# Kernel optimization log

Hardware: AMD Instinct MI355X
Metric: run time of the kernel (lower is better)

## Reference

```python
"""Hybrid parallel-branch decoder: one inference step (prompt group + sample group), DEPTH layers.

Each layer: h = RMSNorm(x); one combined input projection of h is partitioned into
  gated short-conv branch  (h_c, B, C, silu-gate)           width W_CONV
  multi-scale pooling branch (h_p, silu-gate), 4 groups       width W_POOL
  memory cross-attention branch (q, silu-gate), 4 heads       width ATT_WIDTH
  three per-channel merge gates (D_MODEL each, sigmoid).
Each branch output is multiplied by its SiLU gate, projected to D_MODEL, the three
projections are merged with the sigmoid gates, one output projection, residual add.
Final RMSNorm.

Inputs:
  x_prompt     (BATCH, SEQ, D_MODEL)          positions 0..SEQ-1
  x_sample     (DEC_BATCH, DEC_SEQ, D_MODEL)  positions PAST_LEN..PAST_LEN+DEC_SEQ-1
  mem_prompt   (BATCH, N_MEM, D_MODEL)
  cache_mem_k  (DEPTH, DEC_BATCH, N_MEM, ATT_HEADS, ATT_HEAD_DIM)
  cache_mem_v  (DEPTH, DEC_BATCH, N_MEM, ATT_HEADS, ATT_HEAD_DIM)
  state_conv   (DEPTH, DEC_BATCH, CONV_WIDTH-1, W_CONV)   last 2 rows of C*h_c
  state_pool   (DEPTH, DEC_BATCH, POOL_STATE, W_POOL)     last 15 rows of h_p
  weights (stacked over DEPTH where per-layer)
Output tuple:
  (y_prompt        (BATCH, SEQ, D_MODEL),
   y_sample        (DEC_BATCH, DEC_SEQ, D_MODEL),
   new_mem_k_prompt  (DEPTH, BATCH, N_MEM, ATT_HEADS, ATT_HEAD_DIM),
   new_mem_v_prompt  (DEPTH, BATCH, N_MEM, ATT_HEADS, ATT_HEAD_DIM),
   new_conv_prompt   (DEPTH, BATCH, CONV_WIDTH-1, W_CONV),
   new_pool_prompt   (DEPTH, BATCH, POOL_STATE, W_POOL),
   new_conv_sample   (DEPTH, DEC_BATCH, CONV_WIDTH-1, W_CONV),
   new_pool_sample   (DEPTH, DEC_BATCH, POOL_STATE, W_POOL))
"""
import jax, jax.numpy as jnp
from jax import lax
import numpy as np

D_MODEL = 1024
BATCH = 8
SEQ = 2048
DEPTH = 2
DEC_BATCH = 128
DEC_SEQ = 4
PAST_LEN = 16384

N_MEM = 256
ATT_HEADS = 4
ATT_HEAD_DIM = D_MODEL // ATT_HEADS
ATT_WIDTH = ATT_HEADS * ATT_HEAD_DIM
W_CONV = D_MODEL
CONV_WIDTH = 3
W_POOL = D_MODEL
POOL_WINDOWS = (2, 4, 8, 16)
N_POOL_GROUPS = 4
POOL_GROUP = W_POOL // N_POOL_GROUPS
POOL_STATE = 15
EPS = 1e-6
IN_SPLITS = (W_CONV, W_CONV, W_CONV, W_CONV, W_POOL, W_POOL, ATT_WIDTH, ATT_WIDTH, D_MODEL, D_MODEL, D_MODEL)
D_IN = sum(IN_SPLITS)


def rmsnorm(x, g):
    xf = x.astype(jnp.float32)
    y = xf * lax.rsqrt(jnp.mean(xf * xf, axis=-1, keepdims=True) + EPS)
    return (y * g.astype(jnp.float32)).astype(x.dtype)


def mem_keys_values(mem, g, w_kv):
    kv = rmsnorm(mem, g) @ w_kv
    k, v = jnp.split(kv, 2, axis=-1)
    b = mem.shape[0]
    return (k.reshape(b, N_MEM, ATT_HEADS, ATT_HEAD_DIM),
            v.reshape(b, N_MEM, ATT_HEADS, ATT_HEAD_DIM))


def causal_multiscale_pool(p_ext, pos):
    b, l, _ = p_ext.shape
    t = l - POOL_STATE
    pf = p_ext.astype(jnp.float32).reshape(b, l, N_POOL_GROUPS, POOL_GROUP)
    cs = jnp.concatenate([jnp.zeros_like(pf[:, :1]), jnp.cumsum(pf, axis=1)], axis=1)
    end = cs[:, POOL_STATE + 1:]
    means = []
    for g, w in enumerate(POOL_WINDOWS):
        start = cs[:, POOL_STATE + 1 - w: POOL_STATE + 1 - w + t, g]
        cnt = jnp.minimum(pos + 1, w).astype(jnp.float32)[None, :, None]
        means.append((end[:, :, g] - start) / cnt)
    mean = jnp.stack(means, axis=2)
    return mean - pf[:, POOL_STATE:]


def layer(x, mem_k, mem_v, conv_prev, pool_prev, pos,
          norm_g, w_in, conv_w, pool_w, pool_scale, w_br_conv, w_br_pool, w_br_att, w_out):
    b, t, _ = x.shape
    h = rmsnorm(x, norm_g)
    z = h @ w_in
    idx = np.cumsum(IN_SPLITS)[:-1].tolist()
    hc, bc, cc, gc, hp, gp, q, ga, mc, mp, ma = jnp.split(z, idx, axis=-1)

    u = cc * hc
    u_ext = jnp.concatenate([conv_prev.astype(u.dtype), u], axis=1)
    y_conv = conv_w[0] * u_ext[:, 0:t]
    for k in range(1, CONV_WIDTH):
        y_conv = y_conv + conv_w[k] * u_ext[:, k:k + t]
    conv_br = (bc * y_conv * jax.nn.silu(gc)) @ w_br_conv

    p_ext = jnp.concatenate([pool_prev.astype(hp.dtype), hp], axis=1)
    mixed = causal_multiscale_pool(p_ext, pos)
    pooled = jnp.einsum('btgc,gcd->btgd', mixed, pool_w.astype(jnp.float32))
    pooled = pooled.reshape(b, t, W_POOL).astype(x.dtype) * pool_scale
    pool_br = (pooled * jax.nn.silu(gp)) @ w_br_pool

    qh = q.reshape(b, t, ATT_HEADS, ATT_HEAD_DIM)
    s = jnp.einsum('bthd,bmhd->bhtm', qh, mem_k).astype(jnp.float32) * (ATT_HEAD_DIM ** -0.5)
    p = jax.nn.softmax(s, axis=-1).astype(x.dtype)
    o = jnp.einsum('bhtm,bmhd->bthd', p, mem_v).reshape(b, t, ATT_WIDTH)
    att_br = (o * jax.nn.silu(ga)) @ w_br_att

    merged = (jax.nn.sigmoid(mc) * conv_br + jax.nn.sigmoid(mp) * pool_br
              + jax.nn.sigmoid(ma) * att_br)
    x_new = x + merged @ w_out
    return x_new, u_ext[:, -(CONV_WIDTH - 1):], p_ext[:, -POOL_STATE:]


def setup_inputs(seed: int = 0) -> dict:
    key = jax.random.key(seed)
    ks = jax.random.split(key, 24)
    f32 = jnp.float32
    nrm = lambda k, shape, scale: jax.random.normal(k, shape, f32) * scale
    return {
        "x_prompt": nrm(ks[0], (BATCH, SEQ, D_MODEL), 1.0),
        "x_sample": nrm(ks[1], (DEC_BATCH, DEC_SEQ, D_MODEL), 1.0),
        "mem_prompt": nrm(ks[2], (BATCH, N_MEM, D_MODEL), 1.0),
        "cache_mem_k": nrm(ks[3], (DEPTH, DEC_BATCH, N_MEM, ATT_HEADS, ATT_HEAD_DIM), 1.0),
        "cache_mem_v": nrm(ks[4], (DEPTH, DEC_BATCH, N_MEM, ATT_HEADS, ATT_HEAD_DIM), 1.0),
        "state_conv": nrm(ks[5], (DEPTH, DEC_BATCH, CONV_WIDTH - 1, W_CONV), 1.0),
        "state_pool": nrm(ks[6], (DEPTH, DEC_BATCH, POOL_STATE, W_POOL), 1.0),
        "norm_g": 1.0 + nrm(ks[7], (DEPTH, D_MODEL), 0.05),
        "w_in": nrm(ks[8], (DEPTH, D_MODEL, D_IN), D_MODEL ** -0.5),
        "conv_w": nrm(ks[9], (DEPTH, CONV_WIDTH, W_CONV), CONV_WIDTH ** -0.5),
        "pool_w": nrm(ks[10], (DEPTH, N_POOL_GROUPS, POOL_GROUP, POOL_GROUP), POOL_GROUP ** -0.5),
        "pool_scale": 1.0 + nrm(ks[11], (DEPTH, W_POOL), 0.1),
        "mem_norm_g": 1.0 + nrm(ks[12], (DEPTH, D_MODEL), 0.05),
        "w_mem_kv": nrm(ks[13], (DEPTH, D_MODEL, 2 * ATT_WIDTH), D_MODEL ** -0.5),
        "w_br_conv": nrm(ks[14], (DEPTH, W_CONV, D_MODEL), W_CONV ** -0.5),
        "w_br_pool": nrm(ks[15], (DEPTH, W_POOL, D_MODEL), W_POOL ** -0.5),
        "w_br_att": nrm(ks[16], (DEPTH, ATT_WIDTH, D_MODEL), ATT_WIDTH ** -0.5),
        "w_out": nrm(ks[17], (DEPTH, D_MODEL, D_MODEL), D_MODEL ** -0.5),
        "final_norm_g": 1.0 + nrm(ks[18], (D_MODEL,), 0.05),
    }


def reference(x_prompt, x_sample, mem_prompt, cache_mem_k, cache_mem_v, state_conv, state_pool,
              norm_g, w_in, conv_w, pool_w, pool_scale, mem_norm_g, w_mem_kv,
              w_br_conv, w_br_pool, w_br_att, w_out, final_norm_g):
    b_p, t_p, _ = x_prompt.shape
    t_s = x_sample.shape[1]
    pos_p = jnp.arange(t_p, dtype=jnp.int32)
    pos_s = PAST_LEN + jnp.arange(t_s, dtype=jnp.int32)
    xp, xs = x_prompt, x_sample
    mk_p, mv_p, cv_p, pl_p, cv_s, pl_s = [], [], [], [], [], []
    for l in range(DEPTH):
        lw = (norm_g[l], w_in[l], conv_w[l], pool_w[l], pool_scale[l],
              w_br_conv[l], w_br_pool[l], w_br_att[l], w_out[l])
        k_p, v_p = mem_keys_values(mem_prompt, mem_norm_g[l], w_mem_kv[l])
        conv0 = jnp.zeros((b_p, CONV_WIDTH - 1, W_CONV), xp.dtype)
        pool0 = jnp.zeros((b_p, POOL_STATE, W_POOL), xp.dtype)
        xp, c_new, p_new = layer(xp, k_p, v_p, conv0, pool0, pos_p, *lw)
        mk_p.append(k_p); mv_p.append(v_p); cv_p.append(c_new); pl_p.append(p_new)
        xs, c_new_s, p_new_s = layer(xs, cache_mem_k[l], cache_mem_v[l], state_conv[l], state_pool[l],
                                     pos_s, *lw)
        cv_s.append(c_new_s); pl_s.append(p_new_s)
    y_prompt = rmsnorm(xp, final_norm_g)
    y_sample = rmsnorm(xs, final_norm_g)
    return (y_prompt, y_sample, jnp.stack(mk_p), jnp.stack(mv_p), jnp.stack(cv_p), jnp.stack(pl_p),
            jnp.stack(cv_s), jnp.stack(pl_s))
```

## Files before the change

### kernel.hip

```cpp
#include <hip/hip_runtime.h>
#include <cstdio>
#ifndef REP_PH
#define REP_PH 0
#endif
#include <cstdint>

#define LAS __attribute__((address_space(3)))
#define GAS __attribute__((address_space(1)))
typedef unsigned short bf16_t;
typedef short bf16x8 __attribute__((ext_vector_type(8)));
typedef float f32x4 __attribute__((ext_vector_type(4)));
typedef float f32x2 __attribute__((ext_vector_type(2)));
typedef unsigned u32x4 __attribute__((ext_vector_type(4)));
typedef unsigned u32x2 __attribute__((ext_vector_type(2)));

constexpr int DM = 1024;
constexpr int NBATCH = 8, SEQ = 2048, DEPTH = 2, DBATCH = 128, DSEQ = 4;
constexpr int MP = NBATCH * SEQ;
constexpr int MS = DBATCH * DSEQ;
constexpr int MT = MP + MS;
constexpr int NMEM = 256, NHEAD = 4, HDIM = 256;
constexpr int DIN = 11 * DM;
constexpr float EPS = 1e-6f;
constexpr float LOG2E = 1.4426950408889634f;

constexpr size_t MiB = 1u << 20;
constexpr size_t SLOT = 33 * MiB;
constexpr size_t WS_CTL = 0, CTL_ZERO_BYTES = 1 * MiB;
constexpr size_t WS_WIN = 1 * MiB;
constexpr size_t WS_WKV = 45 * MiB;
constexpr size_t WS_WBR = 53 * MiB;
constexpr size_t WS_WO = 65 * MiB;
constexpr size_t WS_PW = 69 * MiB;
constexpr size_t WS_HM = 70 * MiB;
constexpr size_t WS_KB = 78 * MiB;
constexpr size_t WS_VT = 82 * MiB;
constexpr size_t WS_XG = 86 * MiB;
constexpr size_t WS_Z = 119 * MiB;
constexpr size_t WS_PS = WS_Z + 9 * SLOT;
constexpr size_t WS_MIX = WS_PS + SLOT;
constexpr size_t WS_ACONV = WS_MIX + SLOT;
constexpr size_t WS_APOOL = WS_ACONV + SLOT;
constexpr size_t WS_AATT = WS_APOOL + SLOT;
constexpr size_t WS_MRG = WS_AATT + SLOT;
constexpr size_t WS_XNEW = WS_MRG + SLOT;
constexpr size_t WS_END = WS_XNEW + 66 * MiB;
enum ZSlot { Z_U = 0, Z_BS, Z_HP, Z_SGP, Z_Q, Z_SGA, Z_SMC, Z_SMP, Z_SMA };
constexpr int CW_BAR = 4096;
constexpr int CW_RSS = 32768;

constexpr size_t O_YP = 0;
constexpr size_t O_YS = O_YP + (size_t)MP * DM;
constexpr size_t O_MK = O_YS + (size_t)MS * DM;
constexpr size_t O_MV = O_MK + (size_t)DEPTH * NBATCH * NMEM * DM;
constexpr size_t O_CP = O_MV + (size_t)DEPTH * NBATCH * NMEM * DM;
constexpr size_t O_PP = O_CP + (size_t)DEPTH * NBATCH * 2 * DM;
constexpr size_t O_CS = O_PP + (size_t)DEPTH * NBATCH * 15 * DM;
constexpr size_t O_PSM = O_CS + (size_t)DEPTH * DBATCH * 2 * DM;
constexpr size_t O_END = O_PSM + (size_t)DEPTH * DBATCH * 15 * DM;

constexpr int RING_BYTES = 131072;
constexpr int XTRA_OFF = RING_BYTES, XTRA_BYTES = 8192;
constexpr int MISC_OFF = XTRA_OFF + XTRA_BYTES;
constexpr int LDS_BYTES = 147456;
constexpr int NWAVES = 8;

typedef float f32x2_t __attribute__((ext_vector_type(2)));
typedef __bf16 bf16x2_t __attribute__((ext_vector_type(2)));
__device__ __forceinline__ unsigned cvt_pk_bf16(float lo, float hi) { const f32x2_t v = {lo, hi}; const bf16x2_t b = __builtin_convertvector(v, bf16x2_t); return __builtin_bit_cast(unsigned, b); }
__device__ __forceinline__ float bf_lo(unsigned w) { return __uint_as_float(w << 16); }
__device__ __forceinline__ float bf_hi(unsigned w) { return __uint_as_float(w & 0xffff0000u); }
__device__ __forceinline__ u32x4 pack8(f32x4 a, f32x4 b) { u32x4 w; w.x = cvt_pk_bf16(a[0], a[1]); w.y = cvt_pk_bf16(a[2], a[3]); w.z = cvt_pk_bf16(b[0], b[1]); w.w = cvt_pk_bf16(b[2], b[3]); return w; }
__device__ __forceinline__ u32x2 pack4(f32x4 a) { u32x2 w; w.x = cvt_pk_bf16(a[0], a[1]); w.y = cvt_pk_bf16(a[2], a[3]); return w; }
__device__ __forceinline__ void unpack8(u32x4 w, f32x4& a, f32x4& b) { a = (f32x4){bf_lo(w.x), bf_hi(w.x), bf_lo(w.y), bf_hi(w.y)}; b = (f32x4){bf_lo(w.z), bf_hi(w.z), bf_lo(w.w), bf_hi(w.w)}; }
__device__ __forceinline__ float fast_sigmoid(float x) { return __builtin_amdgcn_rcpf(1.0f + __builtin_amdgcn_exp2f(-LOG2E * x)); }
__device__ __forceinline__ f32x4 sigmoid4(f32x4 v) { return (f32x4){fast_sigmoid(v[0]), fast_sigmoid(v[1]), fast_sigmoid(v[2]), fast_sigmoid(v[3])}; }
__device__ __forceinline__ f32x4 silu4(f32x4 v) { return v * sigmoid4(v); }
__device__ __forceinline__ float wave_sum(float v) {
#pragma unroll
    for (int o = 1; o < 64; o <<= 1) v += __shfl_xor(v, o);
    return v;
}
__device__ __forceinline__ float wave_max(float v) {
#pragma unroll
    for (int o = 1; o < 64; o <<= 1) v = fmaxf(v, __shfl_xor(v, o));
    return v;
}
#define LDS_WAIT() asm volatile("s_waitcnt lgkmcnt(0)" ::: "memory")
#define VM_WAIT() asm volatile("s_waitcnt vmcnt(0)" ::: "memory")

namespace pg8 {
constexpr int BM = 256, BK = 64, HALF = 128, HTB = HALF * BK * 2, STAGE_BYTES = 8 * HTB;
__device__ __forceinline__ int lds_byte(int r, int c) { const int st = (r >> 4) * 2 + (c >> 5), rr = r & 15, cc = c & 31, ob = rr * 64 + cc * 2; return st * 1024 + (ob ^ (((ob >> 9) & 1) << 5)); }
__device__ __forceinline__ void stage_rc(int b, int& R, int& C) { const int st = b / 1024, sb = b % 1024, swz = sb ^ (((sb >> 9) & 1) << 5); R = (st >> 1) * 16 + swz / 64; C = (st & 1) * 32 + (swz % 64) / 2; }
__device__ __forceinline__ int perm32(int rho) { const int n = rho >> 4, i = rho & 15; return 8 * (i >> 2) + 4 * n + (i & 3); }

struct Unit { const char* A; const char* B; int kind, pm, pn, aux; };

template <class Epi, class Sched>
__device__ __forceinline__ void gemm_phase(LAS unsigned char* lds, const int K, const int lda, const int ldb, const Sched& S, const Epi& E) {
    int tid = threadIdx.x; asm volatile("" : "+v"(tid));
    const int wid = __builtin_amdgcn_readfirstlane(tid >> 6), lane = tid & 63, wr = wid >> 2, wc = wid & 3, fr = lane & 15, fq = lane >> 4;
    const int nt = K / BK;
    unsigned voffA[2], voffB[2];
#pragma unroll
    for (int i = 0; i < 2; ++i) { int R, C; stage_rc(tid * 16 + i * 8192, R, C); const int Rb = (R & ~31) + perm32(R & 31);
        voffA[i] = (unsigned)(R * lda + C) * 2u; voffB[i] = (unsigned)(Rb * ldb + C) * 2u; }
    const size_t kstep = (size_t)(BK * 2);
    const size_t hstepA = (size_t)HALF * lda * 2, hstepB = (size_t)HALF * ldb * 2;
    const unsigned ldsw = (unsigned)wid * 1024u;
    const int aoff = lds_byte(wr * 64 + fr, fq * 8), boff = lds_byte(wc * 32 + fr, fq * 8);
#define PG8_SA(b, h) (((b) * 2 + (h)) * HTB)
#define PG8_SB(b, h) ((4 + (b) * 2 + (h)) * HTB)
#define PG8_STAGE(bufoff, gbase, voff) do { _Pragma("unroll") for (int _i = 0; _i < 2; ++_i) \
        __builtin_amdgcn_global_load_lds((const unsigned*)((const char*)(gbase) + (voff)[_i]), (LAS unsigned*)(lds + (bufoff) + ldsw + _i * 8192), 16, 0, 0); } while (0)
#define PG8_LDA(dst, b, h) do { _Pragma("unroll") for (int m = 0; m < 4; ++m) _Pragma("unroll") for (int k = 0; k < 2; ++k) dst[m][k] = *(const LAS bf16x8*)(lds + PG8_SA(b, h) + aoff + m * 2048 + k * 1024); } while (0)
#define PG8_LDB(dst, b, h) do { _Pragma("unroll") for (int n = 0; n < 2; ++n) _Pragma("unroll") for (int k = 0; k < 2; ++k) dst[n][k] = *(const LAS bf16x8*)(lds + PG8_SB(b, h) + boff + n * 2048 + k * 1024); } while (0)
#define PG8_MMA(ai, bj, At, Bt) do { __builtin_amdgcn_s_setprio(1); _Pragma("unroll") for (int m = 0; m < 4; ++m) _Pragma("unroll") for (int n = 0; n < 2; ++n) _Pragma("unroll") for (int k = 0; k < 2; ++k) \
        acc[ai][bj][m][n] = __builtin_amdgcn_mfma_f32_16x16x32_bf16(Bt[n][k], At[m][k], acc[ai][bj][m][n], 0, 0, 0); __builtin_amdgcn_s_setprio(0); } while (0)
#define PG8_WAIT_V(n) asm volatile("s_waitcnt vmcnt(" #n ")" ::: "memory")
#define PG8_WAIT_L(n) asm volatile("s_waitcnt lgkmcnt(" #n ")" ::: "memory")
#define PG8_WAIT_VR(rx) do { if ((rx) >= 16) PG8_WAIT_V(24); else if ((rx) >= 8) PG8_WAIT_V(16); else PG8_WAIT_V(8); } while (0)
#define PG8_BAR __builtin_amdgcn_s_barrier()
#define PG8_SCHED __builtin_amdgcn_sched_barrier(0)
    Unit cur, nxt; int ui = 0, relax = 0;
    if (!S.next(0, cur)) return;
    f32x4 acc[2][2][4][2];
#pragma unroll
    for (int a = 0; a < 2; ++a)
#pragma unroll
        for (int b = 0; b < 2; ++b)
#pragma unroll
            for (int m = 0; m < 4; ++m)
#pragma unroll
                for (int n = 0; n < 2; ++n) acc[a][b][m][n] = (f32x4){0.f, 0.f, 0.f, 0.f};
    bf16x8 At[4][2], B0[2][2], B1[2][2];
    const char* cA = cur.A; const char* cB = cur.B;
    E.prefetch(cur, 0, lds, wid, lane);
    PG8_STAGE(PG8_SB(0, 0), cB, voffB); PG8_STAGE(PG8_SB(0, 1), cB + hstepB, voffB); PG8_STAGE(PG8_SA(0, 0), cA, voffA); PG8_STAGE(PG8_SA(0, 1), cA + hstepA, voffA);
    if (wr == 1) PG8_BAR;
    PG8_WAIT_V(2); PG8_BAR;
    PG8_STAGE(PG8_SB(1, 0), cB + kstep, voffB); PG8_STAGE(PG8_SA(1, 0), cA + kstep, voffA); PG8_STAGE(PG8_SB(1, 1), cB + hstepB + kstep, voffB);
    PG8_WAIT_V(6); PG8_BAR;
    for (;;) {
        const bool has_next = S.next(ui + 1, nxt);
        const char* nA = has_next ? nxt.A : cA; const char* nB = has_next ? nxt.B : cB;
#pragma nounroll
        for (int t = 0; t < nt; t += 2) {
            const bool last = (t == nt - 2); const int rx = (t == 0) ? relax : 0;
            const char* a1 = cA + (size_t)(t + 1) * kstep;
            const char* a2 = last ? nA : cA + (size_t)(t + 2) * kstep; const char* b2 = last ? nB : cB + (size_t)(t + 2) * kstep;
            const char* a3 = a2 + kstep; const char* b3 = b2 + kstep;
            PG8_LDB(B0, 0, 0); PG8_LDB(B1, 0, 1); PG8_SCHED; PG8_LDA(At, 0, 0); PG8_STAGE(PG8_SA(1, 1), a1 + hstepA, voffA);
            PG8_WAIT_VR(rx); PG8_WAIT_L(0); PG8_BAR; PG8_MMA(0, 0, At, B0); PG8_MMA(0, 1, At, B1); PG8_BAR; PG8_SCHED;
            PG8_LDA(At, 0, 1); PG8_STAGE(PG8_SB(0, 0), b2, voffB); PG8_STAGE(PG8_SB(0, 1), b2 + hstepB, voffB); PG8_STAGE(PG8_SA(0, 0), a2, voffA);
            PG8_WAIT_VR(rx); PG8_WAIT_L(0); PG8_BAR; PG8_MMA(1, 0, At, B0); PG8_MMA(1, 1, At, B1); PG8_BAR; PG8_SCHED;
            PG8_LDB(B0, 1, 0); PG8_LDB(B1, 1, 1); PG8_SCHED; PG8_LDA(At, 1, 0); PG8_STAGE(PG8_SA(0, 1), a2 + hstepA, voffA);
            PG8_WAIT_V(8); PG8_WAIT_L(0); PG8_BAR; PG8_MMA(0, 0, At, B0); PG8_MMA(0, 1, At, B1); PG8_BAR; PG8_SCHED;
            PG8_LDA(At, 1, 1); PG8_STAGE(PG8_SB(1, 0), b3, voffB); PG8_STAGE(PG8_SB(1, 1), b3 + hstepB, voffB); PG8_STAGE(PG8_SA(1, 0), a3, voffA);
            PG8_WAIT_V(8); PG8_WAIT_L(0); PG8_BAR; PG8_MMA(1, 0, At, B0); PG8_MMA(1, 1, At, B1); PG8_BAR; PG8_SCHED;
        }
        if (wr == 0) PG8_BAR;
        E(acc, cur, wr, wc, fr, fq, lds, ui);
        if (!has_next) break;
        if (!E.keep_acc(cur)) {
#pragma unroll
        for (int a = 0; a < 2; ++a)
#pragma unroll
            for (int b = 0; b < 2; ++b)
#pragma unroll
                for (int m = 0; m < 4; ++m)
#pragma unroll
                    for (int n = 0; n < 2; ++n) acc[a][b][m][n] = (f32x4){0.f, 0.f, 0.f, 0.f};
        }
        relax = E.stores_lb(cur);
        cur = nxt; cA = nA; cB = nB; ++ui;
        E.prefetch(cur, ui, lds, wid, lane);
        if (wr == 1) PG8_BAR;
    }
    PG8_WAIT_V(0);
    PG8_BAR;
#undef PG8_SA
#undef PG8_SB
#undef PG8_STAGE
#undef PG8_LDA
#undef PG8_LDB
#undef PG8_MMA
#undef PG8_WAIT_V
#undef PG8_WAIT_L
#undef PG8_WAIT_VR
#undef PG8_BAR
#undef PG8_SCHED
}
template <int WGM = 8> __device__ __forceinline__ void tile_remap(int L, int nM, int nN, int& pm, int& pn) {
    const int nwg = nM * nN; int wgid = L;
    { const int q = nwg / 8, r = nwg % 8, xcd = wgid % 8, off = wgid / 8; wgid = (xcd < r ? xcd * (q + 1) : r * (q + 1) + (xcd - r) * q) + off; }
    const int nig = WGM * nN, gid = wgid / nig, fm = gid * WGM, gsz = (nM - fm) < WGM ? (nM - fm) : WGM;
    pm = fm + ((wgid % nig) % gsz); pn = (wgid % nig) / gsz;
}
}

#define XB_TMO      128
#define XB_XCNT(j)  (256  + 64 * (j))
#define XB_XSUB(j)  (1280 + 64 * (j))
#define XB_XGEN(j)  (2304 + 64 * (j))
#define XB_TOP      3328
#define XB_TOPGEN   3392
#define XCD_BAR_WORDS 3456
#define XB_SPIN_CAP (1u << 18)
__device__ __forceinline__ unsigned xb_ld(unsigned* p)              { return __hip_atomic_load(p, __ATOMIC_RELAXED, __HIP_MEMORY_SCOPE_AGENT); }
__device__ __forceinline__ unsigned xb_add(unsigned* p, unsigned v) { return __hip_atomic_fetch_add(p, v, __ATOMIC_RELAXED, __HIP_MEMORY_SCOPE_AGENT); }
__device__ __forceinline__ unsigned xb_xcc_id() { return (unsigned)__builtin_amdgcn_s_getreg((3 << 11) | 20) & 0xFu; }
#define XB_SPIN(cond, bar) do { unsigned _sp = 0; while (cond) { __builtin_amdgcn_s_sleep(1); \
    if ((++_sp & 255u) == 0u) { if (xb_ld(&(bar)[XB_TMO])) break; if (_sp > XB_SPIN_CAP) { atomicAdd(&(bar)[XB_TMO], 1u); break; } } } } while (0)
struct XcdBarrier { unsigned* bar; unsigned x; volatile LAS unsigned* st; };
__device__ __forceinline__ XcdBarrier xcd_barrier_post(unsigned* bar, volatile LAS unsigned* st) {
    XcdBarrier b; b.bar = bar; b.x = xb_xcc_id(); b.st = st;
    if (threadIdx.x == 0) (void)xb_add(&bar[XB_XCNT(b.x)], 1u);
    return b;
}
__device__ __forceinline__ void xcd_barrier_complete(unsigned* bar, unsigned x, unsigned& nloc, unsigned& nx) {
    const unsigned G = gridDim.x * gridDim.y * gridDim.z;
    unsigned sum, cnt, mine, sp = 0u;
    for (;;) {
        sum = 0u; cnt = 0u; mine = 0u;
#pragma unroll
        for (unsigned j = 0; j < 16; ++j) { const unsigned c = xb_ld(&bar[XB_XCNT(j)]); sum += c; cnt += (c > 0u) ? 1u : 0u; mine = (j == x) ? c : mine; }
        if (sum == G) break;
        __builtin_amdgcn_s_sleep(1);
        if ((++sp & 255u) == 0u) { if (xb_ld(&bar[XB_TMO])) break; if (sp > XB_SPIN_CAP) { atomicAdd(&bar[XB_TMO], 1u); break; } }
    }
    nloc = mine > 0u ? mine : 1u; nx = cnt > 0u ? cnt : 1u;
}
__device__ __forceinline__ void xcd_barrier(const XcdBarrier& b) {
    asm volatile("s_waitcnt vmcnt(0)" ::: "memory");
    __syncthreads();
    if (threadIdx.x == 0) {
        unsigned* bar = b.bar;
        __builtin_amdgcn_s_waitcnt(0);
        unsigned nloc = b.st[0], nx = b.st[1];
        if (nloc == 0u) { xcd_barrier_complete(bar, b.x, nloc, nx); b.st[0] = nloc; b.st[1] = nx; }
        const unsigned old = xb_add(&bar[XB_XSUB(b.x)], 1u);
        const unsigned gen = old / nloc;
        if (old + 1u == (gen + 1u) * nloc) {
            __builtin_amdgcn_fence(__ATOMIC_RELEASE, "agent");
            asm volatile("s_waitcnt vmcnt(0)" ::: "memory");
            const unsigned og = xb_add(&bar[XB_TOP], 1u);
            const unsigned tg = og / nx;
            if (og + 1u == (tg + 1u) * nx) xb_add(&bar[XB_TOPGEN], 1u);
            else XB_SPIN(xb_ld(&bar[XB_TOPGEN]) == tg, bar);
            __builtin_amdgcn_fence(__ATOMIC_ACQUIRE, "agent");
            xb_add(&bar[XB_XGEN(b.x)], 1u);
            asm volatile("s_waitcnt vmcnt(0)" ::: "memory");
        } else {
            XB_SPIN(xb_ld(&bar[XB_XGEN(b.x)]) == gen, bar);
            __builtin_amdgcn_fence(__ATOMIC_ACQUIRE, "agent");
            asm volatile("s_waitcnt vmcnt(0)" ::: "memory");
        }
    }
    __syncthreads();
}

struct Args { const float* in[19]; float* out; unsigned char* ws; };
enum In { I_XP = 0, I_XS, I_MEM, I_CK, I_CV, I_SCONV, I_SPOOL, I_NG, I_WIN, I_CONVW, I_POOLW, I_PSCALE, I_MNG, I_WKV, I_WBC, I_WBP, I_WBA, I_WOUT, I_FNG };
enum Kind { K_Z = 0, K_KV, K_VT, K_S, K_O, K_POOL, K_BR, K_OUT };

struct Ctx {
    const float* in[19]; float* out; unsigned char* ws;
    LAS unsigned char* lds;
    int tid, lane, wave, G, c, vcu;
    __device__ __forceinline__ bf16_t* z(int slot) const { return (bf16_t*)(ws + WS_Z + (size_t)slot * SLOT); }
    __device__ __forceinline__ float* rss(int i) const { return (float*)(ws + WS_CTL) + CW_RSS + i * 32768; }
};

__device__ __forceinline__ int win_src_col(int np) {
    const int tile = np >> 8, i = np & 255;
    if (tile < 8) return (i < 128) ? (128 * tile + i) : (2 * DM + 128 * tile + (i - 128));
    if (tile < 16) { const int p = tile - 8; return (i < 128) ? (DM + 128 * p + i) : (3 * DM + 128 * p + (i - 128)); }
    return np;
}

__device__ __forceinline__ int gate_dst_row(int sel, int c) {
    const int t = c >> 6, wc = (c >> 4) & 3, fq = (c >> 2) & 3, j = c & 3;
    const int bj = (sel == 0 || sel == 3) ? 1 : 0, n = (sel == 0 || sel == 2) ? 1 : 0;
    return 256 * (28 + t) + 128 * bj + 32 * wc + 8 * fq + 4 * n + j;
}
template <bool SCALE = false, bool GATE = false>
__device__ __forceinline__ void p0_transpose_item(const float* W, int ldw, int srccol0, int k0, bf16_t* WT, int ldt, int dstrow0, LAS float* scr, int lane, const float* gk = nullptr, int gsel = 0) {
    f32x4 wv[8];
#pragma unroll
    for (int i = 0; i < 8; ++i) wv[i] = *(const f32x4*)(W + (size_t)(k0 + 8 * i + (lane >> 3)) * ldw + srccol0 + 4 * (lane & 7));
    if constexpr (SCALE) { float gv[8];
#pragma unroll
        for (int i = 0; i < 8; ++i) gv[i] = gk[k0 + 8 * i + (lane >> 3)];
#pragma unroll
        for (int i = 0; i < 8; ++i) wv[i] *= gv[i]; }
#pragma unroll
    for (int i = 0; i < 8; ++i)
#pragma unroll
        for (int e = 0; e < 4; ++e) scr[(8 * i + (lane >> 3)) * 33 + 4 * (lane & 7) + e] = wv[i][e];
    LDS_WAIT(); asm volatile("" ::: "memory");
    const int c = lane & 7;
#pragma unroll
    for (int j = 0; j < 4; ++j) { const int n = (lane >> 3) + 8 * j; const LAS float* s = scr + (8 * c) * 33 + n;
        u32x4 o; o.x = cvt_pk_bf16(s[0 * 33], s[1 * 33]); o.y = cvt_pk_bf16(s[2 * 33], s[3 * 33]); o.z = cvt_pk_bf16(s[4 * 33], s[5 * 33]); o.w = cvt_pk_bf16(s[6 * 33], s[7 * 33]);
        const int drow = GATE ? gate_dst_row(gsel, dstrow0 + n) : dstrow0 + n;
        *(u32x4*)(WT + (size_t)drow * ldt + k0 + 8 * c) = o; }
    LDS_WAIT(); asm volatile("" ::: "memory");
}

constexpr int XI_LATE = 16 * (DIN / 32) + 16 * 64;
constexpr int XI_IN = 16 * (DIN / 32), XI_KV = 16 * 64, XI_BR = 16 * 32, XI_PWG = 4 * 8, XI_PER_LAYER = XI_IN + XI_KV + 4 * XI_BR + 4 * XI_PWG;
__device__ __forceinline__ void convert_weights(const Ctx& F, int item0, int item1, int gw, int NGW) {
    LAS float* scr = (LAS float*)(F.lds + F.wave * 16384);
    int lane = F.lane; asm volatile("" : "+v"(lane));
    gw = __builtin_amdgcn_readfirstlane(gw); asm volatile("" : "+s"(gw));
    constexpr int I_IN = XI_IN, I_KV = XI_KV, I_BR = XI_BR, I_PWG = XI_PWG, PER_LAYER = XI_PER_LAYER;
    struct XItem { const float* W; bf16_t* WT; const float* gk; int ldw, ldt, dstrow0, gsel; };
    auto decode = [&](int it, XItem& X) -> bool {
        if (it >= item1) return false;
        const int l = it / PER_LAYER; int r = it % PER_LAYER;
        X.gk = nullptr; X.gsel = -1; X.ldt = DM;
        if (r < I_IN) { const int kb = r / (DIN / 32), nb = r % (DIN / 32); const float* Wl = F.in[I_WIN] + (size_t)l * DM * DIN + (size_t)(64 * kb) * DIN;
            X.ldw = DIN; X.gk = F.in[I_NG] + (size_t)l * DM + 64 * kb; X.WT = (bf16_t*)(F.ws + WS_WIN) + (size_t)l * DIN * DM + 64 * kb;
            if (nb >= 7168 / 32) { const int sc = 32 * nb - 7168; X.W = Wl + 32 * nb; X.dstrow0 = sc & 1023; X.gsel = sc >> 10; }
            else { X.W = Wl + win_src_col(32 * nb); X.dstrow0 = 32 * nb; }
            return true; }
        r -= I_IN;
        if (r < I_KV) { const int kb = r / 64, nb = r % 64; X.ldw = 2048; X.W = F.in[I_WKV] + (size_t)l * DM * 2048 + (size_t)(64 * kb) * 2048 + 32 * nb; X.WT = (bf16_t*)(F.ws + WS_WKV) + (size_t)l * 2048 * DM + 64 * kb; X.dstrow0 = 32 * nb; return true; }
        r -= I_KV;
        if (r < 4 * I_BR) { const int wsel = r / I_BR, rr = r % I_BR, kb = rr / 32, nb = rr % 32; X.ldw = DM;
            const float* Wb; bf16_t* Tb;
            if (wsel == 0) { Wb = F.in[I_WBC]; Tb = (bf16_t*)(F.ws + WS_WBR) + ((size_t)l * 3 + 0) * DM * DM; }
            else if (wsel == 1) { Wb = F.in[I_WBP]; Tb = (bf16_t*)(F.ws + WS_WBR) + ((size_t)l * 3 + 1) * DM * DM; }
            else if (wsel == 2) { Wb = F.in[I_WBA]; Tb = (bf16_t*)(F.ws + WS_WBR) + ((size_t)l * 3 + 2) * DM * DM; }
            else { Wb = F.in[I_WOUT]; Tb = (bf16_t*)(F.ws + WS_WO) + (size_t)l * DM * DM; }
            X.W = Wb + (size_t)l * DM * DM + (size_t)(64 * kb) * DM + 32 * nb; X.WT = Tb + 64 * kb; X.dstrow0 = 32 * nb; return true; }
        r -= 4 * I_BR;
        { const int g = r / I_PWG, rr = r % I_PWG, kb = rr / 8, nb = rr % 8;
          X.ldw = 256; X.ldt = 256; X.W = F.in[I_POOLW] + ((size_t)l * 4 + g) * 256 * 256 + (size_t)(64 * kb) * 256 + 32 * nb; X.WT = (bf16_t*)(F.ws + WS_PW) + ((size_t)l * 4 + g) * 256 * 256 + 64 * kb; X.dstrow0 = 32 * nb; }
        return true;
    };
    auto xload = [&](const XItem& X, f32x4 (&wv)[8], float (&gv)[8]) {
#pragma unroll
        for (int i = 0; i < 8; ++i) wv[i] = *(const f32x4*)(X.W + (size_t)(8 * i + (lane >> 3)) * X.ldw + 4 * (lane & 7));
#pragma unroll
        for (int i = 0; i < 8; ++i) gv[i] = X.gk ? X.gk[8 * i + (lane >> 3)] : 1.0f;
    };
    auto xfinish = [&](const XItem& X, const f32x4 (&wv)[8], const float (&gv)[8]) {
#pragma unroll
        for (int i = 0; i < 8; ++i)
#pragma unroll
            for (int e = 0; e < 4; ++e) scr[(8 * i + (lane >> 3)) * 33 + 4 * (lane & 7) + e] = wv[i][e] * gv[i];
        LDS_WAIT(); asm volatile("" ::: "memory");
        const int c = lane & 7;
#pragma unroll
        for (int j = 0; j < 4; ++j) { const int n = (lane >> 3) + 8 * j; const LAS float* s = scr + (8 * c) * 33 + n;
            u32x4 o; o.x = cvt_pk_bf16(s[0 * 33], s[1 * 33]); o.y = cvt_pk_bf16(s[2 * 33], s[3 * 33]); o.z = cvt_pk_bf16(s[4 * 33], s[5 * 33]); o.w = cvt_pk_bf16(s[6 * 33], s[7 * 33]);
            const int drow = (X.gsel >= 0) ? gate_dst_row(X.gsel, X.dstrow0 + n) : X.dstrow0 + n;
            *(u32x4*)(X.WT + (size_t)drow * X.ldt + 8 * c) = o; }
        LDS_WAIT(); asm volatile("" ::: "memory");
    };
    {
        XItem cur, nxt; f32x4 wv[8], wn[8]; float gv[8], gn[8];
        int it = item0 + gw; bool has = decode(it, cur);
        if (has) xload(cur, wv, gv);
        while (has) {
            it += NGW;
            const bool hn = decode(it, nxt);
            if (hn) xload(nxt, wn, gn);
            __builtin_amdgcn_sched_barrier(0);
            xfinish(cur, wv, gv);
            cur = nxt; has = hn;
#pragma unroll
            for (int i = 0; i < 8; ++i) { wv[i] = wn[i]; gv[i] = gn[i]; }
        }
    }
}

__device__ __forceinline__ void p0_prologue(const Ctx& F) {
    LAS float* scr = (LAS float*)(F.lds + F.wave * 16384);
    const int gw = F.vcu * NWAVES + F.wave, NGW = F.G * NWAVES, lane = F.lane;
    convert_weights(F, 0, XI_PER_LAYER, gw, NGW);
#pragma nounroll
    for (int l = 1; l < DEPTH; ++l) convert_weights(F, l * XI_PER_LAYER + XI_LATE, (l + 1) * XI_PER_LAYER, gw, NGW);
    {
        float* rss0 = F.rss(0);
        for (int m0 = 4 * gw; m0 < MT; m0 += 4 * NGW) {
            f32x4 v[4][4];
#pragma unroll
            for (int r = 0; r < 4; ++r) { const int m = m0 + r;
                const f32x4* xr = (const f32x4*)((m < MP) ? F.in[I_XP] + (size_t)m * DM : F.in[I_XS] + (size_t)(m - MP) * DM) + lane;
#pragma unroll
                for (int j = 0; j < 4; ++j) v[r][j] = xr[64 * j]; }
#pragma unroll
            for (int r = 0; r < 4; ++r) { const int m = m0 + r; float s = 0.f;
#pragma unroll
                for (int j = 0; j < 4; ++j) s += (v[r][j].x * v[r][j].x + v[r][j].y * v[r][j].y) + (v[r][j].z * v[r][j].z + v[r][j].w * v[r][j].w);
                s = wave_sum(s);
                if (lane == 0) rss0[m] = s;
                u32x2* o8 = (u32x2*)((bf16_t*)(F.ws + WS_XG) + (size_t)m * DM) + lane;
#pragma unroll
                for (int j = 0; j < 4; ++j) { const f32x4 y = v[r][j]; u32x2 w; w.x = cvt_pk_bf16(y.x, y.y); w.y = cvt_pk_bf16(y.z, y.w); o8[64 * j] = w; } }
        }
    }
    for (int m = gw; m < NBATCH * NMEM; m += NGW) {
        const f32x4* xr = (const f32x4*)(F.in[I_MEM] + (size_t)m * DM) + lane;
        f32x4 v[4], g0[4], g1[4]; float s = 0.f;
#pragma unroll
        for (int j = 0; j < 4; ++j) { v[j] = xr[64 * j]; g0[j] = ((const f32x4*)F.in[I_MNG] + lane)[64 * j]; g1[j] = ((const f32x4*)(F.in[I_MNG] + DM) + lane)[64 * j]; }
#pragma unroll
        for (int j = 0; j < 4; ++j) s += (v[j].x * v[j].x + v[j].y * v[j].y) + (v[j].z * v[j].z + v[j].w * v[j].w);
        const float rstd = rsqrtf(wave_sum(s) * (1.f / DM) + EPS);
        u32x2* o0 = (u32x2*)((bf16_t*)(F.ws + WS_HM) + (size_t)m * DM) + lane;
        u32x2* o1 = (u32x2*)((bf16_t*)(F.ws + WS_HM) + ((size_t)NBATCH * NMEM + m) * DM) + lane;
#pragma unroll
        for (int j = 0; j < 4; ++j) { const f32x4 y0 = v[j] * rstd * g0[j], y1 = v[j] * rstd * g1[j]; u32x2 w;
            w.x = cvt_pk_bf16(y0.x, y0.y); w.y = cvt_pk_bf16(y0.z, y0.w); o0[64 * j] = w; w.x = cvt_pk_bf16(y1.x, y1.y); w.y = cvt_pk_bf16(y1.z, y1.w); o1[64 * j] = w; }
    }
    {
        const size_t n4 = (size_t)DEPTH * DBATCH * 11 * (DM / 4), st = (size_t)F.G * 512;
        for (size_t i0 = (size_t)F.vcu * 512 + F.tid; i0 < n4; i0 += 4 * st) {
            f32x4 v[4];
#pragma unroll
            for (int q = 0; q < 4; ++q) { const size_t i = i0 + q * st; if (i < n4) { const size_t c4 = i % (DM / 4), rowi = i / (DM / 4), k = rowi % 11, lb = rowi / 11; v[q] = ((const f32x4*)F.in[I_SPOOL])[(lb * 15 + 4 + k) * (DM / 4) + c4]; } }
#pragma unroll
            for (int q = 0; q < 4; ++q) { const size_t i = i0 + q * st; if (i < n4) { const size_t c4 = i % (DM / 4), rowi = i / (DM / 4), k = rowi % 11, lb = rowi / 11; ((f32x4*)(F.out + O_PSM))[(lb * 15 + k) * (DM / 4) + c4] = v[q]; } }
        }
    }
}

constexpr size_t TILEB = (size_t)256 * DM * 2;
struct SchedP1 {
    int G, c; const char *XG, *WinT, *HM, *WkvT;
    __device__ __forceinline__ bool next(int i, pg8::Unit& u) const {
        const int L0 = i * G + c;
        if (L0 >= 3000) return false;
        const int L = (L0 < 96) ? 2904 + L0 : L0 - 96;
        if (L < 2904) { int pm, pn; pg8::tile_remap<6>(L, 66, 44, pm, pn); pn = 43 - pn;        u.kind = K_Z; u.pm = pm; u.pn = pn; u.aux = 0; u.A = XG + (size_t)pm * TILEB; u.B = WinT + (size_t)pn * TILEB; return true; }
        if (L < 2968) { const int t = L - 2904; u.kind = K_KV; u.pm = t >> 3; u.pn = t & 7; u.aux = 0; u.A = HM + (size_t)u.pm * TILEB; u.B = WkvT + (size_t)u.pn * TILEB; return true; }
        if (L < 3000) { const int t = L - 2968; u.kind = K_VT; u.pm = t >> 3; u.pn = t & 7; u.aux = 0; u.A = WkvT + (size_t)(4 + u.pm) * TILEB; u.B = HM + (size_t)u.pn * TILEB; return true; }
        return false;
    }
};
struct SchedP2 {
    int G, c; const char *Q, *KB, *PS, *VT, *MIX, *PwT;
    __device__ __forceinline__ bool next(int i, pg8::Unit& u) const {
        const int r = i / 3, ph = i - 3 * r, L = r * G + c; if (L >= 256) return false;
        const int b = L & 7, idx = L >> 3, j = idx & 7, h = idx >> 3;
        if (ph == 1) { u.kind = K_POOL; u.pm = L >> 2; u.pn = L & 3; u.aux = 0;
            u.A = MIX + ((size_t)u.pm * 256 * DM + 256 * u.pn) * 2; u.B = PwT + (size_t)u.pn * 256 * 256 * 2; return true; }
        u.pm = b * 8 + j; u.pn = h; u.aux = 0;
        if (ph == 0) { u.kind = K_S; u.A = Q + ((size_t)u.pm * 256 * DM + 256 * h) * 2; u.B = KB + ((size_t)(b * NHEAD + h) * NMEM * HDIM) * 2; }
        else { u.kind = K_O; u.A = PS + ((size_t)u.pm * 256 * DM + 256 * h) * 2; u.B = VT + ((size_t)b * DM * 256 + (size_t)256 * h * 256) * 2; }
        return true;
    }
};
struct SchedP3 {
    int G, c; const char *AC, *Wbr;
    __device__ __forceinline__ bool next(int i, pg8::Unit& u) const {
        const int tr = i / 3, br = i - 3 * tr, L = tr * G + c; if (L >= 256) return false;
        int pm, pn; pg8::tile_remap(L, 64, 4, pm, pn); u.kind = K_BR; u.pm = pm; u.pn = pn; u.aux = br;
        u.A = AC + (size_t)br * SLOT + (size_t)pm * TILEB; u.B = Wbr + ((size_t)br * DM + 256 * pn) * DM * 2; return true;
    }
};
struct SchedP4 {
    int G, c; const char *MRG, *Wo;
    __device__ __forceinline__ bool next(int i, pg8::Unit& u) const {
        const int L = i * G + c; if (L >= 256) return false;
        int pm, pn; pg8::tile_remap(L, 64, 4, pm, pn); u.kind = K_OUT; u.pm = pm; u.pn = pn; u.aux = 0;
        u.A = MRG + (size_t)pm * TILEB; u.B = Wo + (size_t)pn * TILEB; return true;
    }
};

#define GP(T, base, off) ((T*)((char*)(base) + (unsigned)(off)))
#define GPC(T, base, off) ((const T*)((const char*)(base) + (unsigned)(off)))
template <int PH> struct Epi {
    __device__ __forceinline__ bool keep_acc(const pg8::Unit& u) const { return PH == 4 && u.aux < 2; }
    Ctx F; int l; int rep = 0;
    __device__ __forceinline__ int stores_lb(const pg8::Unit& u) const {
        if constexpr (PH == 1) { if (u.kind == K_Z) return (u.pn < 16) ? 8 : ((u.pm >= 64 && u.pn >= 24 && u.pn < 32) ? 0 : 16); return 16; }
        return 0;
    }
    __device__ __forceinline__ void prefetch(const pg8::Unit& u, int ui, LAS unsigned char* lds, int wid, int lane) const {
        if constexpr (PH == 1) {
            if (u.kind == K_Z && wid == 0) {
                const float* rss = F.rss(l) + u.pm * 256 + lane;
#pragma unroll
                for (int i = 0; i < 4; ++i) __builtin_amdgcn_global_load_lds((const unsigned*)(rss + 64 * i), (LAS unsigned*)(lds + XTRA_OFF + (ui & 1) * 1024 + i * 256), 4, 0, 0);
            }
        }
    }
    __device__ __forceinline__ void operator()(f32x4 (&acc)[2][2][4][2], const pg8::Unit& u, int wr, int wc, int fr, int fq, LAS unsigned char* lds, int ui) const {
        unsigned rl = (unsigned)(wr * 64 + fr), cl = (unsigned)(wc * 32 + 8 * fq);
        asm volatile("" : "+v"(rl), "+v"(cl));
        const unsigned lo2 = (rl * DM + cl) * 2u, lo4 = (rl * DM + cl) * 4u;
        constexpr unsigned RS2 = 16u * DM * 2u, AS2 = 128u * DM * 2u, RS4 = 16u * DM * 4u, AS4 = 128u * DM * 4u;
        if constexpr (PH == 1) {
            if (u.kind == K_Z) {
                const unsigned row0 = (unsigned)u.pm * 256u + rl;
                float rsv[2][4];
                const LAS float* rsl = (const LAS float*)(lds + XTRA_OFF + (ui & 1) * 1024);
#pragma unroll
                for (int ai = 0; ai < 2; ++ai)
#pragma unroll
                    for (int m = 0; m < 4; ++m) rsv[ai][m] = rsl[rl + 128 * ai + 16 * m];
#pragma unroll
                for (int ai = 0; ai < 2; ++ai)
#pragma unroll
                    for (int m = 0; m < 4; ++m) rsv[ai][m] = rsqrtf(rsv[ai][m] * (1.f / DM) + EPS);
                if (u.pn < 8) {
                    const int p = u.pn;
                    char* dst = (char*)(F.z(Z_U) + (size_t)u.pm * 256 * DM + 128 * p);
#pragma unroll
                    for (int ai = 0; ai < 2; ++ai)
#pragma unroll
                        for (int m = 0; m < 4; ++m) {
                            const float rs2 = rsv[ai][m] * rsv[ai][m];
                            const f32x4 o0 = acc[ai][0][m][0] * acc[ai][1][m][0] * rs2, o1 = acc[ai][0][m][1] * acc[ai][1][m][1] * rs2;
                            *GP(u32x4, dst, lo2 + ai * AS2 + m * RS2) = pack8(o0, o1);
                            const unsigned row = row0 + 128 * ai + 16 * m; unsigned oo = 0xffffffffu;
                            if (row < (unsigned)MP) { const unsigned t = row & (SEQ - 1); if (t >= SEQ - 2) oo = (unsigned)(O_CP + (((size_t)l * NBATCH + (row >> 11)) * 2 + (t - (SEQ - 2))) * DM); }
                            else { const unsigned rs_ = row - MP, t = rs_ & 3; if (t >= 2) oo = (unsigned)(O_CS + (((size_t)l * DBATCH + (rs_ >> 2)) * 2 + (t - 2)) * DM); }
                            if (oo != 0xffffffffu) { oo = (oo + 128 * p + cl) * 4u; *GP(f32x4, F.out, oo) = o0; *GP(f32x4, F.out, oo + 16) = o1; }
                            asm volatile("" ::: "memory");
                        }
                } else if (u.pn < 16) {
                    const int p = u.pn - 8;
                    char* dst = (char*)(F.z(Z_BS) + (size_t)u.pm * 256 * DM + 128 * p);
#pragma unroll
                    for (int ai = 0; ai < 2; ++ai)
#pragma unroll
                        for (int m = 0; m < 4; ++m) {
                            const float rs2 = rsv[ai][m] * rsv[ai][m], nrs = -LOG2E * rsv[ai][m];
                            f32x4 o[2];
#pragma unroll
                            for (int n = 0; n < 2; ++n)
#pragma unroll
                                for (int j = 0; j < 4; ++j) { const float g = acc[ai][1][m][n][j]; o[n][j] = (acc[ai][0][m][n][j] * g * rs2) * __builtin_amdgcn_rcpf(1.0f + __builtin_amdgcn_exp2f(g * nrs)); }
                            *GP(u32x4, dst, lo2 + ai * AS2 + m * RS2) = pack8(o[0], o[1]);
                            asm volatile("" ::: "memory");
                        }
                } else if (u.pn >= 28) {
                    char* dc = (char*)(F.z(Z_SMC) + (size_t)u.pm * 256 * DM + 64 * (u.pn - 28));
                    const unsigned odd = (cl >> 3) & 1u, lom = rl * (DM * 2u) + (cl & ~8u);
                    const unsigned o0 = lom + odd * (unsigned)SLOT, o1 = lom + (1u - odd) * (unsigned)(3 * SLOT);
#pragma unroll
                    for (int ai = 0; ai < 2; ++ai)
#pragma unroll
                        for (int m = 0; m < 4; ++m) {
                            const float rs = rsv[ai][m], nrs = -LOG2E * rs;
                            f32x4 r1, r2, ga, sg;
#pragma unroll
                            for (int j = 0; j < 4; ++j) {
                                const float ec = 1.0f + __builtin_amdgcn_exp2f(fminf(acc[ai][0][m][0][j] * nrs, 60.f)), ep = 1.0f + __builtin_amdgcn_exp2f(fminf(acc[ai][0][m][1][j] * nrs, 60.f));
                                const float ea = 1.0f + __builtin_amdgcn_exp2f(fminf(acc[ai][1][m][0][j] * nrs, 60.f)), zs = acc[ai][1][m][1][j];
                                const float ip = __builtin_amdgcn_rcpf(ep); ga[j] = __builtin_amdgcn_rcpf(ea);
                                r1[j] = ep * __builtin_amdgcn_rcpf(ec); r2[j] = ea * ip; sg[j] = (zs * rs) * __builtin_amdgcn_rcpf(1.0f + __builtin_amdgcn_exp2f(zs * nrs)); }
                            const u32x2 p1 = pack4(r1), p2 = pack4(r2), pa = pack4(ga), ps = pack4(sg);
                            const auto s0 = __builtin_amdgcn_permlane16_swap(p1.x, p2.x, false, false), s1 = __builtin_amdgcn_permlane16_swap(p1.y, p2.y, false, false);
                            const auto s2 = __builtin_amdgcn_permlane16_swap(pa.x, ps.x, false, false), s3 = __builtin_amdgcn_permlane16_swap(pa.y, ps.y, false, false);
                            *GP(u32x4, dc, o0 + ai * AS2 + m * RS2) = (u32x4){s0[0], s1[0], s0[1], s1[1]};
                            *GP(u32x4, dc - SLOT, o1 + ai * AS2 + m * RS2) = (u32x4){s2[0], s3[0], s2[1], s3[1]};
                            asm volatile("" ::: "memory");
                        }
                } else {
                    const int slot = Z_HP + ((u.pn - 16) >> 2), cb = 256 * ((u.pn - 16) & 3);
                    char* dst = (char*)(F.z(slot) + (size_t)u.pm * 256 * DM + cb);
                    if (slot == Z_HP) {
#pragma unroll
                        for (int ai = 0; ai < 2; ++ai)
#pragma unroll
                            for (int m = 0; m < 4; ++m) {
                                const float rs = rsv[ai][m];
                                const unsigned row = row0 + 128 * ai + 16 * m; unsigned oo = 0xffffffffu;
                                if (row < (unsigned)MP) { const unsigned t = row & (SEQ - 1); if (t >= SEQ - 15) oo = (unsigned)(O_PP + (((size_t)l * NBATCH + (row >> 11)) * 15 + (t - (SEQ - 15))) * DM); }
                                else { const unsigned rs_ = row - MP; oo = (unsigned)(O_PSM + (((size_t)l * DBATCH + (rs_ >> 2)) * 15 + 11 + (rs_ & 3)) * DM); }
                                if (oo != 0xffffffffu) oo = (oo + cb + cl) * 4u;
#pragma unroll
                                for (int bj = 0; bj < 2; ++bj) {
                                    const f32x4 v0 = acc[ai][bj][m][0] * rs, v1 = acc[ai][bj][m][1] * rs;
                                    if (oo != 0xffffffffu) { *GP(f32x4, F.out, oo + 512 * bj) = v0; *GP(f32x4, F.out, oo + 512 * bj + 16) = v1; }
                                    *GP(u32x4, dst, lo2 + ai * AS2 + m * RS2 + 256 * bj) = pack8(v0, v1);
                                }
                                asm volatile("" ::: "memory");
                            }
                    } else if (slot == Z_Q) {
#pragma unroll
                        for (int ai = 0; ai < 2; ++ai)
#pragma unroll
                            for (int m = 0; m < 4; ++m) {
                                const float rs = rsv[ai][m] * 0.0625f;
#pragma unroll
                                for (int bj = 0; bj < 2; ++bj) *GP(u32x4, dst, lo2 + ai * AS2 + m * RS2 + 256 * bj) = pack8(acc[ai][bj][m][0] * rs, acc[ai][bj][m][1] * rs);
                                asm volatile("" ::: "memory");
                            }
                    } else {
#pragma unroll
                        for (int ai = 0; ai < 2; ++ai)
#pragma unroll
                            for (int m = 0; m < 4; ++m) {
                                const float rs = rsv[ai][m], nrs = -LOG2E * rs;
#pragma unroll
                                for (int bj = 0; bj < 2; ++bj) { f32x4 o[2];
#pragma unroll
                                    for (int n = 0; n < 2; ++n)
#pragma unroll
                                        for (int j = 0; j < 4; ++j) { const float a = acc[ai][bj][m][n][j]; o[n][j] = (a * rs) * __builtin_amdgcn_rcpf(1.0f + __builtin_amdgcn_exp2f(a * nrs)); }
                                    *GP(u32x4, dst, lo2 + ai * AS2 + m * RS2 + 256 * bj) = pack8(o[0], o[1]); }
                                asm volatile("" ::: "memory");
                            }
                    }
                }
            } else if (u.kind == K_KV) {
                const bool isK = u.pn < 4; const int cb = 256 * (u.pn & 3);
                char* od = (char*)(F.out + (isK ? O_MK : O_MV) + ((size_t)l * NBATCH + u.pm) * NMEM * DM + cb);
                char* kb = (char*)((bf16_t*)(F.ws + WS_KB) + ((size_t)u.pm * NHEAD + (u.pn & 3)) * NMEM * HDIM);
                const unsigned lok = (rl * 256u + cl) * 2u;
#pragma unroll
                for (int ai = 0; ai < 2; ++ai)
#pragma unroll
                    for (int m = 0; m < 4; ++m) {
#pragma unroll
                        for (int bj = 0; bj < 2; ++bj) {
                            *GP(f32x4, od, lo4 + ai * AS4 + m * RS4 + 512 * bj) = acc[ai][bj][m][0]; *GP(f32x4, od, lo4 + ai * AS4 + m * RS4 + 512 * bj + 16) = acc[ai][bj][m][1];
                            if (isK) *GP(u32x4, kb, lok + (128 * ai + 16 * m) * 512u + 256 * bj) = pack8(acc[ai][bj][m][0], acc[ai][bj][m][1]);
                        }
                        asm volatile("" ::: "memory");
                    }
            } else {
                char* dst = (char*)((bf16_t*)(F.ws + WS_VT) + ((size_t)u.pn * DM + 256 * u.pm) * 256);
                const unsigned lo = (rl * 256u + cl) * 2u;
#pragma unroll
                for (int ai = 0; ai < 2; ++ai)
#pragma unroll
                    for (int m = 0; m < 4; ++m) {
#pragma unroll
                        for (int bj = 0; bj < 2; ++bj) *GP(u32x4, dst, lo + (128 * ai + 16 * m) * 512u + 256 * bj) = pack8(acc[ai][bj][m][0], acc[ai][bj][m][1]);
                        asm volatile("" ::: "memory");
                    }
            }
        }
        if constexpr (PH == 3) { if (u.kind == K_S) {
            LAS f32x2* X = (LAS f32x2*)(lds + XTRA_OFF);
            float mw[2][4];
#pragma unroll
            for (int ai = 0; ai < 2; ++ai)
#pragma unroll
                for (int m = 0; m < 4; ++m) {
                    float mx = -3.0e38f;
#pragma unroll
                    for (int bj = 0; bj < 2; ++bj)
#pragma unroll
                        for (int n = 0; n < 2; ++n) { acc[ai][bj][m][n] = acc[ai][bj][m][n] * LOG2E; const f32x4 x = acc[ai][bj][m][n]; mx = fmaxf(mx, fmaxf(fmaxf(x[0], x[1]), fmaxf(x[2], x[3]))); }
                    mx = fmaxf(mx, __shfl_xor(mx, 16)); mx = fmaxf(mx, __shfl_xor(mx, 32));
                    float sm = 0.f;
#pragma unroll
                    for (int bj = 0; bj < 2; ++bj)
#pragma unroll
                        for (int n = 0; n < 2; ++n) { f32x4 x = acc[ai][bj][m][n];
#pragma unroll
                            for (int j = 0; j < 4; ++j) x[j] = __builtin_amdgcn_exp2f(x[j] - mx);
                            acc[ai][bj][m][n] = x; sm += (x[0] + x[1]) + (x[2] + x[3]); }
                    sm += __shfl_xor(sm, 16); sm += __shfl_xor(sm, 32);
                    mw[ai][m] = mx;
                    if (fq == 0) X[(rl + 128 * ai + 16 * m) * 4 + wc] = (f32x2){mx, sm};
                    asm volatile("" ::: "memory");
                }
            LDS_WAIT(); __builtin_amdgcn_s_barrier(); asm volatile("" ::: "memory");
            char* dst = (char*)((bf16_t*)(F.ws + WS_PS) + (size_t)u.pm * 256 * DM + 256 * u.pn);
#pragma unroll
            for (int ai = 0; ai < 2; ++ai)
#pragma unroll
                for (int m = 0; m < 4; ++m) {
                    const unsigned r = rl + 128 * ai + 16 * m;
                    const f32x2 p0 = X[r * 4 + 0], p1 = X[r * 4 + 1], p2 = X[r * 4 + 2], p3 = X[r * 4 + 3];
                    const float M = fmaxf(fmaxf(p0.x, p1.x), fmaxf(p2.x, p3.x));
                    const float Ls = p0.y * __builtin_amdgcn_exp2f(p0.x - M) + p1.y * __builtin_amdgcn_exp2f(p1.x - M) + p2.y * __builtin_amdgcn_exp2f(p2.x - M) + p3.y * __builtin_amdgcn_exp2f(p3.x - M);
                    const float f = __builtin_amdgcn_exp2f(mw[ai][m] - M) * __builtin_amdgcn_rcpf(Ls);
#pragma unroll
                    for (int bj = 0; bj < 2; ++bj) *GP(u32x4, dst, lo2 + ai * AS2 + m * RS2 + 256 * bj) = pack8(acc[ai][bj][m][0] * f, acc[ai][bj][m][1] * f);
                    asm volatile("" ::: "memory");
                }
            asm volatile("s_waitcnt vmcnt(0) lgkmcnt(0)" ::: "memory"); __builtin_amdgcn_s_barrier(); asm volatile("" ::: "memory");
        } else {
            const size_t tb = (size_t)u.pm * 256 * DM + 256 * u.pn;
            if (u.kind == K_O) {
                const char* g = (const char*)(F.z(Z_SGA) + tb); char* dst = (char*)((bf16_t*)(F.ws + WS_AATT) + tb);
                u32x4 gw[2][4][2];
#pragma unroll
                for (int ai = 0; ai < 2; ++ai)
#pragma unroll
                    for (int m = 0; m < 4; ++m)
#pragma unroll
                        for (int bj = 0; bj < 2; ++bj) gw[ai][m][bj] = *GPC(u32x4, g, lo2 + ai * AS2 + m * RS2 + 256 * bj);
#pragma unroll
                for (int ai = 0; ai < 2; ++ai) {
#pragma unroll
                    for (int m = 0; m < 4; ++m)
#pragma unroll
                        for (int bj = 0; bj < 2; ++bj) { f32x4 g0, g1; unpack8(gw[ai][m][bj], g0, g1);
                            *GP(u32x4, dst, lo2 + ai * AS2 + m * RS2 + 256 * bj) = pack8(acc[ai][bj][m][0] * g0, acc[ai][bj][m][1] * g1); }
                    asm volatile("" ::: "memory");
                }
            } else {
                const char* g = (const char*)(F.z(Z_SGP) + tb); char* dst = (char*)((bf16_t*)(F.ws + WS_APOOL) + tb);
                const char* ps = (const char*)(F.in[I_PSCALE] + (size_t)l * DM + 256 * u.pn);
                f32x4 sc[2][2];
#pragma unroll
                for (int bj = 0; bj < 2; ++bj) { sc[bj][0] = *GPC(f32x4, ps, (cl + 128 * bj) * 4u); sc[bj][1] = *GPC(f32x4, ps, (cl + 128 * bj) * 4u + 16); }
                u32x4 gw[2][4][2];
#pragma unroll
                for (int ai = 0; ai < 2; ++ai)
#pragma unroll
                    for (int m = 0; m < 4; ++m)
#pragma unroll
                        for (int bj = 0; bj < 2; ++bj) gw[ai][m][bj] = *GPC(u32x4, g, lo2 + ai * AS2 + m * RS2 + 256 * bj);
#pragma unroll
                for (int ai = 0; ai < 2; ++ai) {
#pragma unroll
                    for (int m = 0; m < 4; ++m)
#pragma unroll
                        for (int bj = 0; bj < 2; ++bj) { f32x4 g0, g1; unpack8(gw[ai][m][bj], g0, g1);
                            *GP(u32x4, dst, lo2 + ai * AS2 + m * RS2 + 256 * bj) = pack8(acc[ai][bj][m][0] * sc[bj][0] * g0, acc[ai][bj][m][1] * sc[bj][1] * g1); }
                    asm volatile("" ::: "memory");
                }
            }
        } }
        if constexpr (PH == 4) {
            const size_t tb = (size_t)u.pm * 256 * DM + 256 * u.pn;
            const char* g = (const char*)(F.z(Z_SMC) + tb) + (size_t)u.aux * SLOT; char* dst = (char*)((bf16_t*)(F.ws + WS_MRG) + tb);
            u32x4 gw[2][4][2];
#pragma unroll
            for (int ai = 0; ai < 2; ++ai)
#pragma unroll
                for (int m = 0; m < 4; ++m)
#pragma unroll
                    for (int bj = 0; bj < 2; ++bj) gw[ai][m][bj] = *GPC(u32x4, g + (ai * AS2 + m * RS2), lo2 + 256 * bj);
            if (u.aux < 2) {
#pragma unroll
                for (int ai = 0; ai < 2; ++ai)
#pragma unroll
                    for (int m = 0; m < 4; ++m) {
#pragma unroll
                        for (int bj = 0; bj < 2; ++bj) { f32x4 g0, g1; u32x4 w = gw[ai][m][bj]; asm volatile("" : "+v"(w));
                            unpack8(w, g0, g1); acc[ai][bj][m][0] *= g0; acc[ai][bj][m][1] *= g1; }
                    }
            } else {
#pragma unroll
                for (int ai = 0; ai < 2; ++ai) {
#pragma unroll
                    for (int m = 0; m < 4; ++m)
#pragma unroll
                        for (int bj = 0; bj < 2; ++bj) { f32x4 g0, g1; unpack8(gw[ai][m][bj], g0, g1);
                            *GP(u32x4, dst, lo2 + ai * AS2 + m * RS2 + 256 * bj) = pack8(acc[ai][bj][m][0] * g0, acc[ai][bj][m][1] * g1); }
                    asm volatile("" ::: "memory");
                }
            }
        }
        if constexpr (PH == 5) {
            const size_t tb = (size_t)u.pm * 256 * DM + 256 * u.pn;
            constexpr bool first = false; const bool last = (l + 1 == DEPTH);
            const char* xo = first ? (const char*)(((u.pm < 64) ? F.in[I_XP] : F.in[I_XS] - (size_t)MP * DM) + tb) : (const char*)((const bf16_t*)(F.ws + WS_XG) + tb);
            char* xn = (char*)(F.out + tb);
            char* xg = (char*)((bf16_t*)(F.ws + WS_XG) + tb);
            float* rss = F.rss(l + 1) + u.pm * 256;
#define OUT_ROWS(ai, m, X0, X1) do { float ss = 0.f; \
                _Pragma("unroll") for (int bj = 0; bj < 2; ++bj) { const unsigned o = lo4 + (ai) * AS4 + (m) * RS4 + 512 * bj; \
                    const f32x4 v0 = X0[bj] + acc[ai][bj][m][0], v1 = X1[bj] + acc[ai][bj][m][1]; \
                    ss += (v0[0] * v0[0] + v0[1] * v0[1]) + (v0[2] * v0[2] + v0[3] * v0[3]) + (v1[0] * v1[0] + v1[1] * v1[1]) + (v1[2] * v1[2] + v1[3] * v1[3]); \
                    if (last) { *GP(f32x4, xn, o) = v0; *GP(f32x4, xn, o + 16) = v1; } \
                    else *GP(u32x4, xg, lo2 + (ai) * AS2 + (m) * RS2 + 256 * bj) = pack8(v0, v1); } \
                ss += __shfl_xor(ss, 16); ss += __shfl_xor(ss, 32); \
                if (fq == 0 && rep == 0) __hip_atomic_fetch_add(GP(float, rss, (rl + 128 * (ai) + 16 * (m)) * 4u), ss, __ATOMIC_RELAXED, __HIP_MEMORY_SCOPE_AGENT); } while (0)
            if (first) {
#pragma unroll
                for (int ai = 0; ai < 2; ++ai)
#pragma unroll
                  for (int mh = 0; mh < 2; ++mh) {
                    f32x4 xv[2][2][2];
#pragma unroll
                    for (int mm = 0; mm < 2; ++mm)
#pragma unroll
                        for (int bj = 0; bj < 2; ++bj) { const unsigned o = lo4 + ai * AS4 + (2 * mh + mm) * RS4 + 512 * bj; xv[mm][0][bj] = *GPC(f32x4, xo, o); xv[mm][1][bj] = *GPC(f32x4, xo, o + 16); }
#pragma unroll
                    for (int mm = 0; mm < 2; ++mm) OUT_ROWS(ai, 2 * mh + mm, xv[mm][0], xv[mm][1]);
                    asm volatile("" ::: "memory");
                  }
            } else {
#pragma unroll
                for (int ai = 0; ai < 2; ++ai) {
                    u32x4 xw[4][2];
#pragma unroll
                    for (int m = 0; m < 4; ++m)
#pragma unroll
                        for (int bj = 0; bj < 2; ++bj) xw[m][bj] = *GPC(u32x4, xo, lo2 + ai * AS2 + m * RS2 + 256 * bj);
#pragma unroll
                    for (int m = 0; m < 4; ++m) { f32x4 x0[2], x1[2];
#pragma unroll
                        for (int bj = 0; bj < 2; ++bj) unpack8(xw[m][bj], x0[bj], x1[bj]);
                        OUT_ROWS(ai, m, x0, x1); }
                    asm volatile("" ::: "memory");
                }
            }
#undef OUT_ROWS
        }
    }
};

__device__ __forceinline__ void satt_item(const Ctx& F0, int l, int b, int h) {
    Ctx F = F0; asm volatile("" : "+v"(F.tid)); F.lane = F.tid & 63;
    LAS float* S = (LAS float*)(F.lds + XTRA_OFF);
    LAS float* O = (LAS float*)(F.lds);
    const int lane = F.lane, w = F.wave;
    const size_t cbase = (((size_t)l * DBATCH + b) * NMEM + 32 * w) * DM + 256 * h + 4 * lane;
    const float* Kb = F.in[I_CK] + cbase; const float* Vb = F.in[I_CV] + cbase;
    f32x4 kv[32];
#pragma unroll
    for (int mi = 0; mi < 32; ++mi) kv[mi] = __builtin_nontemporal_load((const f32x4*)(Kb + (size_t)mi * DM));
    f32x4 q[4];
#pragma unroll
    for (int t = 0; t < 4; ++t) { const u32x2 v = *(const u32x2*)(F.z(Z_Q) + (size_t)(MP + 4 * b + t) * DM + 256 * h + 4 * lane); q[t] = (f32x4){bf_lo(v.x), bf_hi(v.x), bf_lo(v.y), bf_hi(v.y)}; }
    const bool hi5 = (lane & 32) != 0, hi4 = (lane & 16) != 0;
#pragma unroll
    for (int mi = 0; mi < 32; ++mi) {
        float d[4];
#pragma unroll
        for (int t = 0; t < 4; ++t) d[t] = (q[t][0] * kv[mi][0] + q[t][1] * kv[mi][1]) + (q[t][2] * kv[mi][2] + q[t][3] * kv[mi][3]);
        const float s0 = hi5 ? d[0] : d[2], k0 = hi5 ? d[2] : d[0], s1 = hi5 ? d[1] : d[3], k1 = hi5 ? d[3] : d[1];
        const float e0 = k0 + __shfl_xor(s0, 32), e1 = k1 + __shfl_xor(s1, 32);
        const float sx = hi4 ? e0 : e1, kx = hi4 ? e1 : e0;
        float f = kx + __shfl_xor(sx, 16);
        f += __builtin_bit_cast(float, __builtin_amdgcn_update_dpp(0, __builtin_bit_cast(int, f), 0xB1, 0xf, 0xf, false));
        f += __builtin_bit_cast(float, __builtin_amdgcn_update_dpp(0, __builtin_bit_cast(int, f), 0x4E, 0xf, 0xf, false));
        f += __builtin_bit_cast(float, __builtin_amdgcn_update_dpp(0, __builtin_bit_cast(int, f), 0x141, 0xf, 0xf, false));
        f += __builtin_bit_cast(float, __builtin_amdgcn_update_dpp(0, __builtin_bit_cast(int, f), 0x140, 0xf, 0xf, false));
        if ((lane & 15) == 0) S[(32 * w + mi) * 4 + (lane >> 4)] = f;
    }
    f32x4 vv[32];
#pragma unroll
    for (int mi = 0; mi < 32; ++mi) vv[mi] = __builtin_nontemporal_load((const f32x4*)(Vb + (size_t)mi * DM));
    __syncthreads();
    if (w < 4) {
        float s[4]; float mx = -3.0e38f;
#pragma unroll
        for (int i = 0; i < 4; ++i) { s[i] = S[(lane + 64 * i) * 4 + w] * LOG2E; mx = fmaxf(mx, s[i]); }
        mx = wave_max(mx); float sm = 0.f;
#pragma unroll
        for (int i = 0; i < 4; ++i) { s[i] = __builtin_amdgcn_exp2f(s[i] - mx); sm += s[i]; }
        sm = wave_sum(sm); const float inv = 1.0f / sm;
#pragma unroll
        for (int i = 0; i < 4; ++i) S[(lane + 64 * i) * 4 + w] = s[i] * inv;
    }
    __syncthreads();
    f32x4 o[4];
#pragma unroll
    for (int t = 0; t < 4; ++t) o[t] = (f32x4){0.f, 0.f, 0.f, 0.f};
#pragma unroll
    for (int mi = 0; mi < 32; ++mi) {
        const f32x4 p = *(const LAS f32x4*)(S + (32 * w + mi) * 4);
#pragma unroll
        for (int t = 0; t < 4; ++t) o[t] += vv[mi] * p[t];
    }
#pragma unroll
    for (int t = 0; t < 4; ++t) *(LAS f32x4*)(O + (w * 4 + t) * 256 + 4 * lane) = o[t];
    __syncthreads();
    if (F.tid < 128) {
        const int t = F.tid >> 5, c8 = (F.tid & 31) * 8;
        f32x4 a0 = (f32x4){0.f, 0.f, 0.f, 0.f}, a1 = a0;
#pragma unroll
        for (int ww = 0; ww < 8; ++ww) { a0 += *(const LAS f32x4*)(O + (ww * 4 + t) * 256 + c8); a1 += *(const LAS f32x4*)(O + (ww * 4 + t) * 256 + c8 + 4); }
        const size_t off = (size_t)(MP + 4 * b + t) * DM + 256 * h + c8;
        f32x4 g0, g1; unpack8(*(const u32x4*)(F.z(Z_SGA) + off), g0, g1);
        *(u32x4*)((bf16_t*)(F.ws + WS_AATT) + off) = pack8(a0 * g0, a1 * g1);
    }
    __syncthreads();
}

#define SATT_BASE(item) ((((size_t)l * DBATCH + ((item) >> 2)) * NMEM + 32 * w) * DM + 256 * ((item) & 3))
#define SATT_LOAD(buf, ptr) do { _Pragma("unroll") for (int mi = 0; mi < 16; ++mi) buf[mi] = __builtin_nontemporal_load((const f32x4*)((const char*)((ptr) + (size_t)mi * DM) + loff)); } while (0)
template <bool HAS_NEXT> __device__ __forceinline__ void satt_body(const Ctx& F, int l, int it, int nx, f32x4 (&A)[16], f32x4 (&B)[16], unsigned loff) {
    LAS float* S = (LAS float*)(F.lds + XTRA_OFF);
    LAS float* O = (LAS float*)(F.lds);
    const int lane = F.lane, w = F.wave;
    const bool hi5 = (lane & 32) != 0, hi4 = (lane & 16) != 0;
    const int b = it >> 2, h = it & 3;
    const size_t cb = SATT_BASE(it), cn = SATT_BASE(nx);
    f32x4 q[4];
#pragma unroll
    for (int t = 0; t < 4; ++t) { const u32x2 v = *(const u32x2*)(F.z(Z_Q) + (size_t)(MP + 4 * b + t) * DM + 256 * h + 4 * lane); q[t] = (f32x4){bf_lo(v.x), bf_hi(v.x), bf_lo(v.y), bf_hi(v.y)}; }
#define SATT_QK(buf, m0) do { _Pragma("unroll") for (int mi = 0; mi < 16; ++mi) { float d[4]; \
        _Pragma("unroll") for (int t = 0; t < 4; ++t) d[t] = (q[t][0] * buf[mi][0] + q[t][1] * buf[mi][1]) + (q[t][2] * buf[mi][2] + q[t][3] * buf[mi][3]); \
        const float s0 = hi5 ? d[0] : d[2], k0 = hi5 ? d[2] : d[0], s1 = hi5 ? d[1] : d[3], k1 = hi5 ? d[3] : d[1]; \
        const float e0 = k0 + __shfl_xor(s0, 32), e1 = k1 + __shfl_xor(s1, 32); \
        const float sx = hi4 ? e0 : e1, kx = hi4 ? e1 : e0; \
        float f = kx + __shfl_xor(sx, 16); \
        f += __builtin_bit_cast(float, __builtin_amdgcn_update_dpp(0, __builtin_bit_cast(int, f), 0xB1, 0xf, 0xf, false)); \
        f += __builtin_bit_cast(float, __builtin_amdgcn_update_dpp(0, __builtin_bit_cast(int, f), 0x4E, 0xf, 0xf, false)); \
        f += __builtin_bit_cast(float, __builtin_amdgcn_update_dpp(0, __builtin_bit_cast(int, f), 0x141, 0xf, 0xf, false)); \
        f += __builtin_bit_cast(float, __builtin_amdgcn_update_dpp(0, __builtin_bit_cast(int, f), 0x140, 0xf, 0xf, false)); \
        if ((lane & 15) == 0) S[(32 * w + (m0) + mi) * 4 + (lane >> 4)] = f; } } while (0)
#define SATT_PV(buf, m0) do { _Pragma("unroll") for (int mi = 0; mi < 16; ++mi) { const f32x4 p = *(const LAS f32x4*)(S + (32 * w + (m0) + mi) * 4); \
        _Pragma("unroll") for (int t = 0; t < 4; ++t) o[t] += buf[mi] * p[t]; } } while (0)
    __builtin_amdgcn_sched_barrier(0);
    SATT_QK(A, 0);
    __builtin_amdgcn_sched_barrier(0);
    SATT_LOAD(A, F.in[I_CV] + cb);
    __builtin_amdgcn_sched_barrier(0);
    SATT_QK(B, 16);
    __builtin_amdgcn_sched_barrier(0);
    SATT_LOAD(B, F.in[I_CV] + cb + (size_t)16 * DM);
    __builtin_amdgcn_sched_barrier(0);
    __syncthreads();
    if (w < 4) {
        float s[4]; float mx = -3.0e38f;
#pragma unroll
        for (int i = 0; i < 4; ++i) { s[i] = S[(lane + 64 * i) * 4 + w] * LOG2E; mx = fmaxf(mx, s[i]); }
        mx = wave_max(mx); float sm = 0.f;
#pragma unroll
        for (int i = 0; i < 4; ++i) { s[i] = __builtin_amdgcn_exp2f(s[i] - mx); sm += s[i]; }
        sm = wave_sum(sm); const float inv = 1.0f / sm;
#pragma unroll
        for (int i = 0; i < 4; ++i) S[(lane + 64 * i) * 4 + w] = s[i] * inv;
    }
    __syncthreads();
    f32x4 o[4];
#pragma unroll
    for (int t = 0; t < 4; ++t) o[t] = (f32x4){0.f, 0.f, 0.f, 0.f};
    SATT_PV(A, 0);
    __builtin_amdgcn_sched_barrier(0);
    if constexpr (HAS_NEXT) SATT_LOAD(A, F.in[I_CK] + cn);
    __builtin_amdgcn_sched_barrier(0);
    SATT_PV(B, 16);
    __builtin_amdgcn_sched_barrier(0);
    if constexpr (HAS_NEXT) SATT_LOAD(B, F.in[I_CK] + cn + (size_t)16 * DM);
    __builtin_amdgcn_sched_barrier(0);
#pragma unroll
    for (int t = 0; t < 4; ++t) *(LAS f32x4*)(O + (w * 4 + t) * 256 + 4 * lane) = o[t];
    __syncthreads();
    if (F.tid < 128) {
        const int t = F.tid >> 5, c8 = (F.tid & 31) * 8;
        f32x4 a0 = (f32x4){0.f, 0.f, 0.f, 0.f}, a1 = a0;
#pragma unroll
        for (int ww = 0; ww < 8; ++ww) { a0 += *(const LAS f32x4*)(O + (ww * 4 + t) * 256 + c8); a1 += *(const LAS f32x4*)(O + (ww * 4 + t) * 256 + c8 + 4); }
        const size_t off = (size_t)(MP + 4 * b + t) * DM + 256 * h + c8;
        f32x4 g0, g1; unpack8(*(const u32x4*)(F.z(Z_SGA) + off), g0, g1);
        *(u32x4*)((bf16_t*)(F.ws + WS_AATT) + off) = pack8(a0 * g0, a1 * g1);
    }
    __syncthreads();
#undef SATT_QK
#undef SATT_PV
}
__device__ __forceinline__ void satt_pair(const Ctx& F0, int l, int it0, int it1) {
    Ctx F = F0; asm volatile("" : "+v"(F.tid)); F.lane = F.tid & 63;
    const int w = F.wave;
    unsigned loff = (unsigned)F.lane * 16u; asm volatile("" : "+v"(loff));
    f32x4 A[16], B[16];
    { const size_t cb = SATT_BASE(it0); SATT_LOAD(A, F.in[I_CK] + cb); SATT_LOAD(B, F.in[I_CK] + cb + (size_t)16 * DM); }
    satt_body<true>(F, l, it0, it1, A, B, loff);
    satt_body<false>(F, l, it1, it1, A, B, loff);
}
#undef SATT_BASE
#undef SATT_LOAD
__device__ __forceinline__ void satt_stream(const Ctx& F, int l) {
    int it = F.c;
#pragma nounroll
    for (; it + F.G < 512; it += 2 * F.G) satt_pair(F, l, it, it + F.G);
    if (it < 512) satt_item(F, l, it >> 2, it & 3);
}

struct V8 { f32x4 a, b; };
__device__ __forceinline__ V8 v8_zero() { V8 r; r.a = (f32x4){0.f, 0.f, 0.f, 0.f}; r.b = r.a; return r; }
__device__ __forceinline__ V8 ld_bf8(const bf16_t* p) { V8 r; unpack8(*(const u32x4*)p, r.a, r.b); return r; }
__device__ __forceinline__ V8 ld_f8(const float* p) { V8 r; r.a = *(const f32x4*)p; r.b = *(const f32x4*)(p + 4); return r; }
template <int W, bool PROMPT> __device__ __forceinline__ void cm_task(const Ctx& F, int l, int rq, int c0) {
    const bf16_t* U = F.z(Z_U) + c0; const bf16_t* BS = F.z(Z_BS) + c0; const bf16_t* HP = F.z(Z_HP) + c0;
    bf16_t* AC = (bf16_t*)(F.ws + WS_ACONV) + c0; bf16_t* MX = (bf16_t*)(F.ws + WS_MIX) + c0;
    const int r0 = 4 * rq, t0 = r0 & (SEQ - 1), b = rq - MP / 4;
    const f32x4 z4 = (f32x4){0.f, 0.f, 0.f, 0.f};
    u32x4 uw[6], bw[4], xw[W + 3];
    V8 us[2];
    const float* sp = F.in[I_SPOOL] + ((size_t)l * DBATCH + b) * 15 * DM + c0;
    if constexpr (PROMPT) {
#pragma unroll
        for (int j = 0; j < 6; ++j) { const int row = (j >= 2 || t0 != 0) ? r0 - 2 + j : r0; uw[j] = *(const u32x4*)(U + (size_t)row * DM); }
#pragma unroll
        for (int j = 0; j < W + 3; ++j) { const int row = (t0 - (W - 1) + j >= 0) ? r0 - (W - 1) + j : r0; xw[j] = *(const u32x4*)(HP + (size_t)row * DM); }
    } else {
        const float* sc = F.in[I_SCONV] + ((size_t)l * DBATCH + b) * 2 * DM + c0;
#pragma unroll
        for (int j = 0; j < 2; ++j) us[j] = ld_f8(sc + j * DM);
#pragma unroll
        for (int j = 2; j < 6; ++j) uw[j] = *(const u32x4*)(U + (size_t)(r0 - 2 + j) * DM);
#pragma unroll
        for (int j = 0; j < W + 3; ++j) { constexpr int dummy = 0; (void)dummy; const int e = 16 - W + j;
            if (e >= 15) xw[j] = *(const u32x4*)(HP + (size_t)(r0 + e - 15) * DM); }
    }
    V8 tpre[8];
    if constexpr (!PROMPT) {
#pragma unroll
        for (int i = 0; i < 8; ++i) if (i < W - 1) tpre[i] = ld_f8(sp + (size_t)(16 - W + i) * DM);
    }
#pragma unroll
    for (int k = 0; k < 4; ++k) bw[k] = *(const u32x4*)(BS + (size_t)(r0 + k) * DM);
    const float* cw = F.in[I_CONVW] + (size_t)l * 3 * DM + c0;
    const V8 w0 = ld_f8(cw), w1 = ld_f8(cw + DM), w2 = ld_f8(cw + 2 * DM);
    {
        V8 u[6];
#pragma unroll
        for (int j = 0; j < 6; ++j) {
            if (PROMPT || j >= 2) { unpack8(uw[j], u[j].a, u[j].b); if (PROMPT && j < 2 && t0 == 0) { u[j].a = z4; u[j].b = z4; } }
            else u[j] = us[j];
        }
#pragma unroll
        for (int k = 0; k < 4; ++k) {
            V8 bs; unpack8(bw[k], bs.a, bs.b);
            const f32x4 y0 = w0.a * u[k].a + w1.a * u[k + 1].a + w2.a * u[k + 2].a, y1 = w0.b * u[k].b + w1.b * u[k + 1].b + w2.b * u[k + 2].b;
            *(u32x4*)(AC + (size_t)(r0 + k) * DM) = pack8(bs.a * y0, bs.b * y1);
        }
    }
    {
        auto gettok = [&](int j) -> V8 { V8 v; unpack8(xw[j], v.a, v.b); return v; };
        V8 s = v8_zero(), x0 = s, x1 = s, x2 = s;
        if constexpr (PROMPT) {
#pragma unroll
            for (int j = 0; j < W; ++j) { V8 v = gettok(j); if (j < W - 1 && t0 - (W - 1) + j < 0) { v.a = z4; v.b = z4; }
                s.a += v.a; s.b += v.b; if (j == 0) x0 = v; if (j == 1) x1 = v; if (j == 2) x2 = v; }
            if (W == 2) x2 = gettok(2);
        } else {
            constexpr int NS = W - 1;
#pragma unroll
            for (int j0 = 0; j0 < NS; j0 += 8) {
                V8 t[8];
#pragma unroll
                for (int i = 0; i < 8; ++i) if (j0 + i < NS) { if (j0 == 0) t[i] = tpre[i]; else t[i] = ld_f8(sp + (size_t)(16 - W + j0 + i) * DM); }
#pragma unroll
                for (int i = 0; i < 8; ++i) if (j0 + i < NS) { const int j = j0 + i; s.a += t[i].a; s.b += t[i].b; if (j == 0) x0 = t[i]; if (j == 1) x1 = t[i]; if (j == 2) x2 = t[i]; }
            }
            { const V8 v = gettok(W - 1); s.a += v.a; s.b += v.b; if (W - 1 == 1) x1 = v; if (W - 1 == 2) x2 = v; }
            if (W == 2) x2 = gettok(2);
        }
#pragma unroll
        for (int k = 0; k < 4; ++k) {
            const V8 tk = gettok(W - 1 + k);
            const int cnt = PROMPT ? ((t0 + k + 1 < W) ? (t0 + k + 1) : W) : W;
            const float inv = 1.0f / (float)cnt;
            *(u32x4*)(MX + (size_t)(r0 + k) * DM) = pack8(s.a * inv - tk.a, s.b * inv - tk.b);
            if (k < 3) { const V8 xo = (k == 0) ? x0 : (k == 1 ? x1 : x2), xn = gettok(W + k); s.a += xn.a - xo.a; s.b += xn.b - xo.b; }
        }
    }
}

template <int K> __device__ __forceinline__ f32x4 small_tile(const Ctx& F, const bf16_t* A, int lda, const bf16_t* Bt, int ldb, int lane) {
    constexpr int KS = K / 8 / 32;
    const int fr = lane & 15, fq = lane >> 4, w = F.wave;
    const bf16_t* ap = A + (size_t)fr * lda + w * (K / 8) + 8 * fq;
    const bf16_t* bp = Bt + (size_t)fr * ldb + w * (K / 8) + 8 * fq;
    bf16x8 a[4][KS], b[2][KS];
#pragma unroll
    for (int ks = 0; ks < KS; ++ks) {
#pragma unroll
        for (int cg = 0; cg < 2; ++cg) b[cg][ks] = *(const bf16x8*)(bp + (size_t)(16 * cg) * ldb + 32 * ks);
#pragma unroll
        for (int rg = 0; rg < 4; ++rg) a[rg][ks] = *(const bf16x8*)(ap + (size_t)(16 * rg) * lda + 32 * ks);
    }
    __builtin_amdgcn_sched_barrier(0);
    LAS f32x4* P = (LAS f32x4*)F.lds;
#pragma unroll
    for (int rg = 0; rg < 4; ++rg)
#pragma unroll
        for (int cg = 0; cg < 2; ++cg) {
            f32x4 acc = (f32x4){0.f, 0.f, 0.f, 0.f};
#pragma unroll
            for (int ks = 0; ks < KS; ++ks) acc = __builtin_amdgcn_mfma_f32_16x16x32_bf16(b[cg][ks], a[rg][ks], acc, 0, 0, 0);
            P[(w * 8 + rg * 2 + cg) * 64 + lane] = acc;
        }
    __syncthreads();
    f32x4 s = P[(0 * 8 + w) * 64 + lane];
#pragma unroll
    for (int ww = 1; ww < 8; ++ww) s += P[(ww * 8 + w) * 64 + lane];
    __syncthreads();
    return s;
}
__device__ __forceinline__ f32x4 ld_bf4(const bf16_t* p) { const u32x2 v = *(const u32x2*)p; return (f32x4){bf_lo(v.x), bf_hi(v.x), bf_lo(v.y), bf_hi(v.y)}; }
__device__ __forceinline__ void st_bf4(bf16_t* p, f32x4 v) { u32x2 w; w.x = cvt_pk_bf16(v[0], v[1]); w.y = cvt_pk_bf16(v[2], v[3]); *(u32x2*)p = w; }
#define SMALL_IDS() int lane = F.lane; asm volatile("" : "+v"(lane)); const int fr = lane & 15, fq = lane >> 4; \
    const int r0 = MP + 64 * (t >> 5), n0 = 32 * (t & 31), row = r0 + 16 * (F.wave >> 1) + fr, col = n0 + 16 * (F.wave & 1) + 4 * fq; \
    const size_t off = (size_t)row * DM + col
__device__ __forceinline__ void small_pool(const Ctx& F, int l) {
    for (int t = F.c; t < 256; t += F.G) { SMALL_IDS();
        const int g = n0 >> 8;
        const f32x4 ps = *(const f32x4*)(F.in[I_PSCALE] + (size_t)l * DM + col), sg = ld_bf4(F.z(Z_SGP) + off);
        const f32x4 acc = small_tile<256>(F, (const bf16_t*)(F.ws + WS_MIX) + (size_t)r0 * DM + 256 * g, DM, (const bf16_t*)(F.ws + WS_PW) + (((size_t)l * 4 + g) * 256 + (n0 & 255)) * 256, 256, lane);
        st_bf4((bf16_t*)(F.ws + WS_APOOL) + off, acc * ps * sg);
    }
}
constexpr int SS_PITCH = 144, SS_SLAB = 96 * SS_PITCH;
constexpr int SS_GATE_OFF = 8 * SS_SLAB;
static_assert(SS_GATE_OFF + 3 * 64 * 64 <= XTRA_OFF, "small-tile LDS map");
struct SmallStage { u32x4 a[8], b[4]; };
__device__ __forceinline__ void small_stage_load(SmallStage& s, const bf16_t* ap, const bf16_t* bp) {
#pragma unroll
    for (int q = 0; q < 8; ++q) s.a[q] = *(const u32x4*)(ap + (size_t)(8 * q) * DM);
#pragma unroll
    for (int q = 0; q < 4; ++q) s.b[q] = *(const u32x4*)(bp + (size_t)(8 * q) * DM);
}
__device__ __forceinline__ void small_stage_mma(const SmallStage& s, LAS unsigned char* wl, unsigned wo, unsigned ro, f32x4 (&tot)[4][2]) {
#pragma unroll
    for (int q = 0; q < 8; ++q) *(LAS u32x4*)(wl + wo + q * (8 * SS_PITCH)) = s.a[q];
#pragma unroll
    for (int q = 0; q < 4; ++q) *(LAS u32x4*)(wl + wo + (64 + 8 * q) * SS_PITCH) = s.b[q];
    bf16x8 a[4][2], b[2][2];
#pragma unroll
    for (int ks = 0; ks < 2; ++ks) {
#pragma unroll
        for (int cg = 0; cg < 2; ++cg) b[cg][ks] = *(const LAS bf16x8*)(wl + ro + (64 + 16 * cg) * SS_PITCH + 64 * ks);
#pragma unroll
        for (int rg = 0; rg < 4; ++rg) a[rg][ks] = *(const LAS bf16x8*)(wl + ro + (16 * rg) * SS_PITCH + 64 * ks);
    }
#pragma unroll
    for (int rg = 0; rg < 4; ++rg)
#pragma unroll
        for (int cg = 0; cg < 2; ++cg)
#pragma unroll
            for (int ks = 0; ks < 2; ++ks) tot[rg][cg] = __builtin_amdgcn_mfma_f32_16x16x32_bf16(b[cg][ks], a[rg][ks], tot[rg][cg], 0, 0, 0);
}
__device__ __forceinline__ f32x4 small_reduce(const Ctx& F, const f32x4 (&tot)[4][2], int lane) {
    LAS f32x4* P = (LAS f32x4*)F.lds;
    const int w = F.wave;
    __syncthreads();
#pragma unroll
    for (int rg = 0; rg < 4; ++rg)
#pragma unroll
        for (int cg = 0; cg < 2; ++cg) P[(w * 8 + rg * 2 + cg) * 64 + lane] = tot[rg][cg];
    __syncthreads();
    f32x4 s = P[(0 * 8 + w) * 64 + lane];
#pragma unroll
    for (int ww = 1; ww < 8; ++ww) s += P[(ww * 8 + w) * 64 + lane];
    __syncthreads();
    return s;
}
#define SMALL_STAGE_IDS() const int w = F.wave; LAS unsigned char* wl = F.lds + w * SS_SLAB; \
    const unsigned wo = (unsigned)((lane >> 3) * SS_PITCH + (lane & 7) * 16), ro = (unsigned)(fr * SS_PITCH + fq * 16); \
    const size_t lrow = (size_t)(lane >> 3) * DM + w * 128 + 8 * (lane & 7)
__device__ __forceinline__ void small_branches(const Ctx& F, int l) {
    for (int t = F.c; t < 256; t += F.G) { SMALL_IDS(); SMALL_STAGE_IDS();
        const bf16_t* ap = (const bf16_t*)(F.ws + WS_ACONV) + (size_t)r0 * DM + lrow;
        const bf16_t* bp = (const bf16_t*)(F.ws + WS_WBR) + (((size_t)l * 3) * DM + n0) * DM + lrow;
#define SB_A(s) ((const bf16_t*)((const char*)ap + (size_t)((s) >> 1) * SLOT) + 64 * ((s) & 1))
#define SB_B(s) (bp + (size_t)((s) >> 1) * DM * DM + 64 * ((s) & 1))
        u32x4 gv[2];
        int tid_ = F.tid; asm volatile("" : "+v"(tid_));
#pragma unroll
        for (int i = 0; i < 2; ++i) { const int p = tid_ + 512 * i; if (p < 768) gv[i] = *(const u32x4*)((const char*)(F.z(Z_SMC) + (size_t)(r0 + ((p & 255) >> 2)) * DM + n0 + 8 * (p & 3)) + (size_t)(p >> 8) * SLOT); }
        SmallStage st[3];
        f32x4 tot[4][2];
#pragma unroll
        for (int rg = 0; rg < 4; ++rg)
#pragma unroll
            for (int cg = 0; cg < 2; ++cg) tot[rg][cg] = (f32x4){0.f, 0.f, 0.f, 0.f};
        small_stage_load(st[0], SB_A(0), SB_B(0)); small_stage_load(st[1], SB_A(1), SB_B(1));
        __builtin_amdgcn_sched_barrier(0);
#pragma unroll
        for (int i = 0; i < 2; ++i) { const int p = tid_ + 512 * i; if (p < 768) *(LAS u32x4*)(F.lds + SS_GATE_OFF + 16 * p) = gv[i]; }
#pragma unroll
        for (int s = 0; s < 6; ++s) {
            if (s + 2 < 6) small_stage_load(st[(s + 2) % 3], SB_A(s + 2), SB_B(s + 2));
            __builtin_amdgcn_sched_barrier(0);
            small_stage_mma(st[s % 3], wl, wo, ro, tot);
            if (s & 1) {
                if (s == 1) __syncthreads();
                const LAS unsigned char* gl = F.lds + SS_GATE_OFF + (s >> 1) * 4096 + fr * 64 + fq * 8;
#pragma unroll
                for (int rg = 0; rg < 4; ++rg)
#pragma unroll
                    for (int cg = 0; cg < 2; ++cg) { const u32x2 g = *(const LAS u32x2*)(gl + rg * 1024 + cg * 32); tot[rg][cg] = tot[rg][cg] * (f32x4){bf_lo(g.x), bf_hi(g.x), bf_lo(g.y), bf_hi(g.y)}; }
            }
            __builtin_amdgcn_sched_barrier(0);
        }
#undef SB_A
#undef SB_B
        const f32x4 s4 = small_reduce(F, tot, lane);
        st_bf4((bf16_t*)(F.ws + WS_MRG) + off, s4);
    }
}
__device__ __forceinline__ void small_out(const Ctx& F, int l) {
    for (int t = F.c; t < 256; t += F.G) { SMALL_IDS(); SMALL_STAGE_IDS();
        f32x4 xold;
        xold = ld_bf4((const bf16_t*)(F.ws + WS_XG) + off);
        const bf16_t* ap = (const bf16_t*)(F.ws + WS_MRG) + (size_t)r0 * DM + lrow;
        const bf16_t* bp = (const bf16_t*)(F.ws + WS_WO) + ((size_t)l * DM + n0) * DM + lrow;
        SmallStage st[2];
        f32x4 tot[4][2];
#pragma unroll
        for (int rg = 0; rg < 4; ++rg)
#pragma unroll
            for (int cg = 0; cg < 2; ++cg) tot[rg][cg] = (f32x4){0.f, 0.f, 0.f, 0.f};
        small_stage_load(st[0], ap, bp); small_stage_load(st[1], ap + 64, bp + 64);
        __builtin_amdgcn_sched_barrier(0);
        small_stage_mma(st[0], wl, wo, ro, tot);
        __builtin_amdgcn_sched_barrier(0);
        small_stage_mma(st[1], wl, wo, ro, tot);
        const f32x4 acc = small_reduce(F, tot, lane);
        const f32x4 v = xold + acc;
        if (l + 1 < DEPTH) st_bf4((bf16_t*)(F.ws + WS_XG) + off, v); else *(f32x4*)(F.out + off) = v;
        float ss = (v[0] * v[0] + v[1] * v[1]) + (v[2] * v[2] + v[3] * v[3]);
        ss += __shfl_xor(ss, 16); ss += __shfl_xor(ss, 32);
        if (fq == 0) __hip_atomic_fetch_add(F.rss(l + 1) + row, ss, __ATOMIC_RELAXED, __HIP_MEMORY_SCOPE_AGENT);
    }
}

__global__ void __launch_bounds__(NWAVES * 64, 2) fwd_megakernel(Args args) {
    extern __shared__ __attribute__((aligned(16))) unsigned char lds_raw[];
    Ctx F;
#pragma unroll
    for (int i = 0; i < 19; ++i) F.in[i] = args.in[i];
    F.out = args.out; F.ws = args.ws;
    F.lds = (LAS unsigned char*)lds_raw;
    F.tid = threadIdx.x; F.lane = F.tid & 63; F.wave = __builtin_amdgcn_readfirstlane(F.tid >> 6);
    F.G = gridDim.x; F.c = blockIdx.x; F.vcu = (F.G % 8 == 0) ? (F.c % 8) * (F.G / 8) + F.c / 8 : F.c;
    volatile LAS unsigned* MISC = (volatile LAS unsigned*)(F.lds + MISC_OFF);
    if (F.tid < 32) MISC[F.tid] = 0u;
    __syncthreads();
    unsigned* ctl = (unsigned*)(F.ws + WS_CTL);
    XcdBarrier bar = xcd_barrier_post(ctl + CW_BAR, MISC + 8);
#define GRID_BAR() xcd_barrier(bar)

    for (int rep = 0; rep < (REP_PH == 6 ? 2 : 1); ++rep) {
    p0_prologue(F);
    GRID_BAR();
    }
    const char* ws = (const char*)F.ws;
#pragma nounroll
    for (int l = 0; l < DEPTH; ++l) {
        for (int rep = 0; rep < (REP_PH == 1 ? 2 : 1); ++rep) {
            SchedP1 S{F.G, F.c, ws + WS_XG, ws + WS_WIN + (size_t)l * DIN * DM * 2, ws + WS_HM + (size_t)l * NBATCH * NMEM * DM * 2, ws + WS_WKV + (size_t)l * 2048 * DM * 2};
            Epi<1> E{F, l};
            pg8::gemm_phase(F.lds, DM, DM, DM, S, E);
            if (l + 1 < DEPTH && rep == 0) {
                const int nfull = 3000 % F.G, j = F.c - nfull;
                if (j >= 0) convert_weights(F, (l + 1) * XI_PER_LAYER, (l + 1) * XI_PER_LAYER + XI_LATE, j * NWAVES + F.wave, (F.G - nfull) * NWAVES);
            }
        GRID_BAR();
        }
        for (int rep = 0; rep < (REP_PH == 2 ? 2 : 1); ++rep) {
            const int att_pos = (F.c >> 3) % 3;
#pragma nounroll
            for (int pos = 0; pos < 3; ++pos) {
            if (att_pos == pos) satt_stream(F, l);
            if (pos == 0) { {
                int lane = F.lane; asm volatile("" : "+v"(lane));
                const int cvl = lane & 31, rqi = lane >> 5;
                for (int pg = F.c; pg < 256; pg += F.G) {
                    const int pm = pg >> 2, g = pg & 3, c0 = 256 * g + 8 * cvl;
                    for (int k = 0; k < 4; ++k) { const int rq = 2 * (32 * pm + F.wave + 8 * k) + rqi;
                        if (g == 0) cm_task<2, true>(F, l, rq, c0); else if (g == 1) cm_task<4, true>(F, l, rq, c0); else if (g == 2) cm_task<8, true>(F, l, rq, c0); else cm_task<16, true>(F, l, rq, c0); }
                }
                for (int t = F.c; t < 256; t += F.G) {
                    const int g = (t & 31) >> 3, c0 = 256 * g + 8 * cvl, rq = 2 * (MP / 8 + 8 * (t >> 5) + F.wave) + rqi;
                    if (g == 0) cm_task<2, false>(F, l, rq, c0); else if (g == 1) cm_task<4, false>(F, l, rq, c0); else if (g == 2) cm_task<8, false>(F, l, rq, c0); else cm_task<16, false>(F, l, rq, c0);
                }
            }
            asm volatile("s_waitcnt vmcnt(0)" ::: "memory"); __syncthreads();
            }
            if (pos == 1) { {
                SchedP2 S{F.G, F.c, (const char*)F.z(Z_Q), ws + WS_KB, ws + WS_PS, ws + WS_VT, ws + WS_MIX, ws + WS_PW + (size_t)l * 4 * 256 * 256 * 2};
                Epi<3> E{F, l};
                pg8::gemm_phase(F.lds, 256, DM, 256, S, E);
            }
            small_pool(F, l);
            }
            }
        GRID_BAR();
        }
        for (int rep = 0; rep < (REP_PH == 4 ? 2 : 1); ++rep) {
            SchedP3 S{F.G, F.c, ws + WS_ACONV, ws + WS_WBR + (size_t)l * 3 * DM * DM * 2};
            Epi<4> E{F, l};
            pg8::gemm_phase(F.lds, DM, DM, DM, S, E);
            small_branches(F, l);
        GRID_BAR();
        }
        for (int rep = 0; rep < (REP_PH == 5 ? 2 : 1); ++rep) {
            SchedP4 S{F.G, F.c, ws + WS_MRG, ws + WS_WO + (size_t)l * DM * DM * 2};
            Epi<5> E{F, l, rep};
            pg8::gemm_phase(F.lds, DM, DM, DM, S, E);
            if (rep == 0) small_out(F, l);
        GRID_BAR();
        }
    }
    {
        int lane = F.lane; asm volatile("" : "+v"(lane));
        const int gw = F.vcu * NWAVES + F.wave, NGW = F.G * NWAVES;
        const f32x4* gp = (const f32x4*)F.in[I_FNG] + lane; f32x4 gv[4];
#pragma unroll
        for (int j = 0; j < 4; ++j) gv[j] = gp[64 * j];
        const float* rss = F.rss(DEPTH);
        for (int m0 = 4 * gw; m0 < MT; m0 += 4 * NGW) {
            f32x4 v[4][4]; float rs[4];
#pragma unroll
            for (int r = 0; r < 4; ++r) { rs[r] = rss[m0 + r]; const f32x4* xr = (const f32x4*)(F.out + (size_t)(m0 + r) * DM) + lane;
#pragma unroll
                for (int j = 0; j < 4; ++j) v[r][j] = xr[64 * j]; }
#pragma unroll
            for (int r = 0; r < 4; ++r) { const float rstd = rsqrtf(rs[r] * (1.f / DM) + EPS); f32x4* xr = (f32x4*)(F.out + (size_t)(m0 + r) * DM) + lane;
#pragma unroll
                for (int j = 0; j < 4; ++j) xr[64 * j] = v[r][j] * rstd * gv[j]; }
        }
    }
}

extern "C" void kernel_launch(void* const* d_in, const int* in_sizes, int n_in, void* d_out, int out_size, void* d_ws, size_t ws_size, hipStream_t stream) {
    static int grid = 0;
    if (grid == 0) {
        if (n_in != 19 || (size_t)out_size != O_END || ws_size < WS_END) { fprintf(stderr, "kernel_launch: unexpected shapes: n_in %d out %d ws %zu (need %zu / %zu)\n", n_in, out_size, ws_size, (size_t)O_END, (size_t)WS_END); grid = -1; return; }
        int dev = 0, cus = 0, per_cu = 0;
        if (hipGetDevice(&dev) != hipSuccess || hipDeviceGetAttribute(&cus, hipDeviceAttributeMultiprocessorCount, dev) != hipSuccess) { grid = -1; return; }
        if (hipFuncSetAttribute((const void*)fwd_megakernel, hipFuncAttributeMaxDynamicSharedMemorySize, LDS_BYTES) != hipSuccess) { fprintf(stderr, "kernel_launch: hipFuncSetAttribute failed\n"); grid = -1; return; }
        if (hipOccupancyMaxActiveBlocksPerMultiprocessor(&per_cu, (const void*)fwd_megakernel, NWAVES * 64, LDS_BYTES) != hipSuccess || per_cu < 1) { fprintf(stderr, "kernel_launch: occupancy query says %d blocks per CU\n", per_cu); grid = -1; return; }
        (void)hipGetLastError();
        grid = cus;
    }
    if (grid < 0) return;
    (void)hipMemsetAsync((char*)d_ws + WS_CTL, 0, CTL_ZERO_BYTES, stream);
    Args a{};
    for (int i = 0; i < 19; ++i) a.in[i] = (const float*)d_in[i];
    a.out = (float*)d_out; a.ws = (unsigned char*)d_ws;
    hipLaunchKernelGGL(fwd_megakernel, dim3(grid), dim3(NWAVES * 64), LDS_BYTES, stream, a);
}
```

Measured before the change: 1.392 ms.

## Replace grid barriers with per-tile counter handoffs and fuse final RMSNorm

Swaps several grid-wide barriers between the pooling/attention, branch-projection and output phases for per-row-block atomic counters, so each workgroup waits only for the tiles it depends on. The final RMSNorm moves into the last output-projection epilogue using cross-tile row sums, and the separate final pass is skipped. Late weight conversion and the pool-state copy are moved into idle workgroups of the first GEMM phase, and some stores now use buffer stores with cache-policy bits. The handoff path only runs when the grid is 256 workgroups, and the counter logic brings risks of spin deadlock and memory ordering errors. One exp2 clamp is removed.

```diff
diff --git a/kernel.hip b/kernel.hip
--- a/kernel.hip
+++ b/kernel.hip
@@ -47,6 +47,10 @@
 constexpr size_t WS_END = WS_XNEW + 66 * MiB;
 enum ZSlot { Z_U = 0, Z_BS, Z_HP, Z_SGP, Z_Q, Z_SGA, Z_SMC, Z_SMP, Z_SMA };
 constexpr int CW_BAR = 4096;
+constexpr int CW_SP = 12288;
+constexpr int CW_FN = 16384;
+constexpr int CW_MG = 20480;
+constexpr int CW_P2 = 24576;
 constexpr int CW_RSS = 32768;
 
 constexpr size_t O_YP = 0;
@@ -309,7 +313,8 @@
     LDS_WAIT(); asm volatile("" ::: "memory");
 }
 
-constexpr int XI_LATE = 16 * (DIN / 32) + 16 * 64;
+constexpr int XI_LATE = 16 * (DIN / 32);
+constexpr int XI_OWN = 16 * (DIN / 32) + 16 * 64;
 constexpr int XI_IN = 16 * (DIN / 32), XI_KV = 16 * 64, XI_BR = 16 * 32, XI_PWG = 4 * 8, XI_PER_LAYER = XI_IN + XI_KV + 4 * XI_BR + 4 * XI_PWG;
 __device__ __forceinline__ void convert_weights(const Ctx& F, int item0, int item1, int gw, int NGW) {
     LAS float* scr = (LAS float*)(F.lds + F.wave * 16384);
@@ -383,7 +388,7 @@
     const int gw = F.vcu * NWAVES + F.wave, NGW = F.G * NWAVES, lane = F.lane;
     convert_weights(F, 0, XI_PER_LAYER, gw, NGW);
 #pragma nounroll
-    for (int l = 1; l < DEPTH; ++l) convert_weights(F, l * XI_PER_LAYER + XI_LATE, (l + 1) * XI_PER_LAYER, gw, NGW);
+    for (int l = 1; l < DEPTH; ++l) convert_weights(F, l * XI_PER_LAYER + XI_LATE, l * XI_PER_LAYER + XI_OWN, gw, NGW);
     {
         float* rss0 = F.rss(0);
         for (int m0 = 4 * gw; m0 < MT; m0 += 4 * NGW) {
@@ -418,15 +423,16 @@
         for (int j = 0; j < 4; ++j) { const f32x4 y0 = v[j] * rstd * g0[j], y1 = v[j] * rstd * g1[j]; u32x2 w;
             w.x = cvt_pk_bf16(y0.x, y0.y); w.y = cvt_pk_bf16(y0.z, y0.w); o0[64 * j] = w; w.x = cvt_pk_bf16(y1.x, y1.y); w.y = cvt_pk_bf16(y1.z, y1.w); o1[64 * j] = w; }
     }
-    {
-        const size_t n4 = (size_t)DEPTH * DBATCH * 11 * (DM / 4), st = (size_t)F.G * 512;
-        for (size_t i0 = (size_t)F.vcu * 512 + F.tid; i0 < n4; i0 += 4 * st) {
-            f32x4 v[4];
-#pragma unroll
-            for (int q = 0; q < 4; ++q) { const size_t i = i0 + q * st; if (i < n4) { const size_t c4 = i % (DM / 4), rowi = i / (DM / 4), k = rowi % 11, lb = rowi / 11; v[q] = ((const f32x4*)F.in[I_SPOOL])[(lb * 15 + 4 + k) * (DM / 4) + c4]; } }
-#pragma unroll
-            for (int q = 0; q < 4; ++q) { const size_t i = i0 + q * st; if (i < n4) { const size_t c4 = i % (DM / 4), rowi = i / (DM / 4), k = rowi % 11, lb = rowi / 11; ((f32x4*)(F.out + O_PSM))[(lb * 15 + k) * (DM / 4) + c4] = v[q]; } }
-        }
+}
+__device__ __forceinline__ void pool_state_copy(const Ctx& F, int gi, int gn) {
+    int tid = F.tid; asm volatile("" : "+v"(tid));
+    const size_t n4 = (size_t)DEPTH * DBATCH * 11 * (DM / 4), st = (size_t)gn * 512;
+    for (size_t i0 = (size_t)gi * 512 + tid; i0 < n4; i0 += 4 * st) {
+        f32x4 v[4];
+#pragma unroll
+        for (int q = 0; q < 4; ++q) { const size_t i = i0 + q * st; if (i < n4) { const size_t c4 = i % (DM / 4), rowi = i / (DM / 4), k = rowi % 11, lb = rowi / 11; v[q] = ((const f32x4*)F.in[I_SPOOL])[(lb * 15 + 4 + k) * (DM / 4) + c4]; } }
+#pragma unroll
+        for (int q = 0; q < 4; ++q) { const size_t i = i0 + q * st; if (i < n4) { const size_t c4 = i % (DM / 4), rowi = i / (DM / 4), k = rowi % 11, lb = rowi / 11; ((f32x4*)(F.out + O_PSM))[(lb * 15 + k) * (DM / 4) + c4] = v[q]; } }
     }
 }
 
@@ -437,7 +443,9 @@
         const int L0 = i * G + c;
         if (L0 >= 3000) return false;
         const int L = (L0 < 96) ? 2904 + L0 : L0 - 96;
-        if (L < 2904) { int pm, pn; pg8::tile_remap<6>(L, 66, 44, pm, pn); pn = 43 - pn;        u.kind = K_Z; u.pm = pm; u.pn = pn; u.aux = 0; u.A = XG + (size_t)pm * TILEB; u.B = WinT + (size_t)pn * TILEB; return true; }
+        if (L < 2904) { int pm, pn;
+            if (L < 1056) { pg8::tile_remap<6>(L, 66, 16, pm, pn); pn = 43 - pn; } else { pg8::tile_remap<6>(L - 1056, 66, 28, pm, pn); pn = 27 - pn; }
+            u.kind = K_Z; u.pm = pm; u.pn = pn; u.aux = 0; u.A = XG + (size_t)pm * TILEB; u.B = WinT + (size_t)pn * TILEB; return true; }
         if (L < 2968) { const int t = L - 2904; u.kind = K_KV; u.pm = t >> 3; u.pn = t & 7; u.aux = 0; u.A = HM + (size_t)u.pm * TILEB; u.B = WkvT + (size_t)u.pn * TILEB; return true; }
         if (L < 3000) { const int t = L - 2968; u.kind = K_VT; u.pm = t >> 3; u.pn = t & 7; u.aux = 0; u.A = WkvT + (size_t)(4 + u.pm) * TILEB; u.B = HM + (size_t)u.pn * TILEB; return true; }
         return false;
@@ -475,9 +483,21 @@
 
 #define GP(T, base, off) ((T*)((char*)(base) + (unsigned)(off)))
 #define GPC(T, base, off) ((const T*)((const char*)(base) + (unsigned)(off)))
+__device__ __forceinline__ void wt_store16(unsigned char* ws, const void* p, u32x4 v) {
+    const __amdgpu_buffer_rsrc_t r = __builtin_amdgcn_make_buffer_rsrc(ws, 0, 0x7fffffff, 0x00027000);
+    __builtin_amdgcn_raw_buffer_store_b128(v, r, (int)(unsigned)((const unsigned char*)p - ws), 0, 16);
+}
+__device__ __forceinline__ void wt_store16o(unsigned char* ws, unsigned uoff, unsigned loff, u32x4 v) {
+    const __amdgpu_buffer_rsrc_t r = __builtin_amdgcn_make_buffer_rsrc(ws, 0, 0x7fffffff, 0x00027000);
+    __builtin_amdgcn_raw_buffer_store_b128(v, r, (int)loff, (int)uoff, 16);
+}
+__device__ __forceinline__ void wt_store8(unsigned char* ws, const void* p, u32x2 v) {
+    const __amdgpu_buffer_rsrc_t r = __builtin_amdgcn_make_buffer_rsrc(ws, 0, 0x7fffffff, 0x00027000);
+    __builtin_amdgcn_raw_buffer_store_b64(v, r, (int)(unsigned)((const unsigned char*)p - ws), 0, 16);
+}
 template <int PH> struct Epi {
     __device__ __forceinline__ bool keep_acc(const pg8::Unit& u) const { return PH == 4 && u.aux < 2; }
-    Ctx F; int l; int rep = 0;
+    Ctx F; int l; int rep = 0; bool fuse_fn = false; bool handoff = false;
     __device__ __forceinline__ int stores_lb(const pg8::Unit& u) const {
         if constexpr (PH == 1) { if (u.kind == K_Z) return (u.pn < 16) ? 8 : ((u.pm >= 64 && u.pn >= 24 && u.pn < 32) ? 0 : 16); return 16; }
         return 0;
@@ -553,7 +573,7 @@
                             f32x4 r1, r2, ga, sg;
 #pragma unroll
                             for (int j = 0; j < 4; ++j) {
-                                const float ec = 1.0f + __builtin_amdgcn_exp2f(fminf(acc[ai][0][m][0][j] * nrs, 60.f)), ep = 1.0f + __builtin_amdgcn_exp2f(fminf(acc[ai][0][m][1][j] * nrs, 60.f));
+                                const float ec = 1.0f + __builtin_amdgcn_exp2f(acc[ai][0][m][0][j] * nrs)  , ep = 1.0f + __builtin_amdgcn_exp2f(fminf(acc[ai][0][m][1][j] * nrs, 60.f));
                                 const float ea = 1.0f + __builtin_amdgcn_exp2f(fminf(acc[ai][1][m][0][j] * nrs, 60.f)), zs = acc[ai][1][m][1][j];
                                 const float ip = __builtin_amdgcn_rcpf(ep); ga[j] = __builtin_amdgcn_rcpf(ea);
                                 r1[j] = ep * __builtin_amdgcn_rcpf(ec); r2[j] = ea * ip; sg[j] = (zs * rs) * __builtin_amdgcn_rcpf(1.0f + __builtin_amdgcn_exp2f(zs * nrs)); }
@@ -693,14 +713,14 @@
 #pragma unroll
                     for (int m = 0; m < 4; ++m)
 #pragma unroll
-                        for (int bj = 0; bj < 2; ++bj) gw[ai][m][bj] = *GPC(u32x4, g, lo2 + ai * AS2 + m * RS2 + 256 * bj);
+                        for (int bj = 0; bj < 2; ++bj) gw[ai][m][bj] = *GPC(u32x4, g + (ai * AS2 + m * RS2), lo2 + 256 * bj);
 #pragma unroll
                 for (int ai = 0; ai < 2; ++ai) {
 #pragma unroll
                     for (int m = 0; m < 4; ++m)
 #pragma unroll
                         for (int bj = 0; bj < 2; ++bj) { f32x4 g0, g1; unpack8(gw[ai][m][bj], g0, g1);
-                            *GP(u32x4, dst, lo2 + ai * AS2 + m * RS2 + 256 * bj) = pack8(acc[ai][bj][m][0] * g0, acc[ai][bj][m][1] * g1); }
+                            wt_store16o(F.ws, (unsigned)(WS_AATT + tb * 2) + ai * AS2 + m * RS2, lo2 + 256 * bj, pack8(acc[ai][bj][m][0] * g0, acc[ai][bj][m][1] * g1)); }
                     asm volatile("" ::: "memory");
                 }
             } else {
@@ -715,16 +735,21 @@
 #pragma unroll
                     for (int m = 0; m < 4; ++m)
 #pragma unroll
-                        for (int bj = 0; bj < 2; ++bj) gw[ai][m][bj] = *GPC(u32x4, g, lo2 + ai * AS2 + m * RS2 + 256 * bj);
+                        for (int bj = 0; bj < 2; ++bj) gw[ai][m][bj] = *GPC(u32x4, g + (ai * AS2 + m * RS2), lo2 + 256 * bj);
 #pragma unroll
                 for (int ai = 0; ai < 2; ++ai) {
 #pragma unroll
                     for (int m = 0; m < 4; ++m)
 #pragma unroll
                         for (int bj = 0; bj < 2; ++bj) { f32x4 g0, g1; unpack8(gw[ai][m][bj], g0, g1);
-                            *GP(u32x4, dst, lo2 + ai * AS2 + m * RS2 + 256 * bj) = pack8(acc[ai][bj][m][0] * sc[bj][0] * g0, acc[ai][bj][m][1] * sc[bj][1] * g1); }
+                            wt_store16o(F.ws, (unsigned)(WS_APOOL + tb * 2) + ai * AS2 + m * RS2, lo2 + 256 * bj, pack8(acc[ai][bj][m][0] * sc[bj][0] * g0, acc[ai][bj][m][1] * sc[bj][1] * g1)); }
                     asm volatile("" ::: "memory");
                 }
+            }
+            asm volatile("s_waitcnt vmcnt(0)" ::: "memory");
+            if (handoff) {
+                __builtin_amdgcn_s_barrier();
+                if (F.tid == 0) (void)xb_add((unsigned*)(F.ws + WS_CTL) + CW_P2 + 128 * l + u.pm, 1u);
             }
         } }
         if constexpr (PH == 4) {
@@ -753,8 +778,13 @@
                     for (int m = 0; m < 4; ++m)
 #pragma unroll
                         for (int bj = 0; bj < 2; ++bj) { f32x4 g0, g1; unpack8(gw[ai][m][bj], g0, g1);
-                            *GP(u32x4, dst, lo2 + ai * AS2 + m * RS2 + 256 * bj) = pack8(acc[ai][bj][m][0] * g0, acc[ai][bj][m][1] * g1); }
+                            wt_store16o(F.ws, (unsigned)(WS_MRG + tb * 2) + ai * AS2 + m * RS2, lo2 + 256 * bj, pack8(acc[ai][bj][m][0] * g0, acc[ai][bj][m][1] * g1)); }
                     asm volatile("" ::: "memory");
+                }
+                asm volatile("s_waitcnt vmcnt(0)" ::: "memory");
+                if (handoff) {
+                    __builtin_amdgcn_s_barrier();
+                    if (F.tid == 0) (void)xb_add((unsigned*)(F.ws + WS_CTL) + CW_MG + 128 * l + u.pm, 1u);
                 }
             }
         }
@@ -765,6 +795,44 @@
             char* xn = (char*)(F.out + tb);
             char* xg = (char*)((bf16_t*)(F.ws + WS_XG) + tb);
             float* rss = F.rss(l + 1) + u.pm * 256;
+            if (l + 1 == DEPTH && fuse_fn) {
+#pragma unroll
+                for (int ai = 0; ai < 2; ++ai) {
+                    u32x4 xw[4][2];
+#pragma unroll
+                    for (int m = 0; m < 4; ++m)
+#pragma unroll
+                        for (int bj = 0; bj < 2; ++bj) xw[m][bj] = *GPC(u32x4, xo, lo2 + ai * AS2 + m * RS2 + 256 * bj);
+#pragma unroll
+                    for (int m = 0; m < 4; ++m) { float ss = 0.f;
+#pragma unroll
+                        for (int bj = 0; bj < 2; ++bj) { f32x4 x0, x1; unpack8(xw[m][bj], x0, x1);
+                            const f32x4 v0 = x0 + acc[ai][bj][m][0], v1 = x1 + acc[ai][bj][m][1]; acc[ai][bj][m][0] = v0; acc[ai][bj][m][1] = v1;
+                            ss += (v0[0] * v0[0] + v0[1] * v0[1]) + (v0[2] * v0[2] + v0[3] * v0[3]) + (v1[0] * v1[0] + v1[1] * v1[1]) + (v1[2] * v1[2] + v1[3] * v1[3]); }
+                        ss += __shfl_xor(ss, 16); ss += __shfl_xor(ss, 32);
+                        if (fq == 0 && rep == 0) __hip_atomic_fetch_add(GP(float, rss, (rl + 128 * ai + 16 * m) * 4u), ss, __ATOMIC_RELAXED, __HIP_MEMORY_SCOPE_AGENT); }
+                    asm volatile("" ::: "memory");
+                }
+                asm volatile("s_waitcnt vmcnt(0)" ::: "memory"); __builtin_amdgcn_s_barrier();
+                if (F.tid == 0) { unsigned* fc = (unsigned*)(F.ws + WS_CTL) + CW_FN + u.pm; if (rep == 0) (void)xb_add(fc, 1u); XB_SPIN(xb_ld(fc) < 4u, (unsigned*)(F.ws + WS_CTL) + CW_BAR); }
+                __builtin_amdgcn_s_barrier();
+                const char* gp = (const char*)(F.in[I_FNG] + 256 * u.pn);
+                f32x4 gn[2][2];
+#pragma unroll
+                for (int bj = 0; bj < 2; ++bj) { gn[bj][0] = *GPC(f32x4, gp, (cl + 128 * bj) * 4u); gn[bj][1] = *GPC(f32x4, gp, (cl + 128 * bj) * 4u + 16); }
+#pragma unroll
+                for (int ai = 0; ai < 2; ++ai)
+#pragma unroll
+                    for (int m = 0; m < 4; ++m) {
+                        const float rs = __hip_atomic_load(GP(float, rss, (rl + 128 * ai + 16 * m) * 4u), __ATOMIC_RELAXED, __HIP_MEMORY_SCOPE_AGENT);
+                        const float rstd = rsqrtf(rs * (1.f / DM) + EPS);
+#pragma unroll
+                        for (int bj = 0; bj < 2; ++bj) { const unsigned o = lo4 + ai * AS4 + m * RS4 + 512 * bj;
+                            *GP(f32x4, xn, o) = acc[ai][bj][m][0] * rstd * gn[bj][0]; *GP(f32x4, xn, o + 16) = acc[ai][bj][m][1] * rstd * gn[bj][1]; }
+                        asm volatile("" ::: "memory");
+                    }
+                return;
+            }
 #define OUT_ROWS(ai, m, X0, X1) do { float ss = 0.f; \
                 _Pragma("unroll") for (int bj = 0; bj < 2; ++bj) { const unsigned o = lo4 + (ai) * AS4 + (m) * RS4 + 512 * bj; \
                     const f32x4 v0 = X0[bj] + acc[ai][bj][m][0], v1 = X1[bj] + acc[ai][bj][m][1]; \
@@ -872,7 +940,7 @@
         for (int ww = 0; ww < 8; ++ww) { a0 += *(const LAS f32x4*)(O + (ww * 4 + t) * 256 + c8); a1 += *(const LAS f32x4*)(O + (ww * 4 + t) * 256 + c8 + 4); }
         const size_t off = (size_t)(MP + 4 * b + t) * DM + 256 * h + c8;
         f32x4 g0, g1; unpack8(*(const u32x4*)(F.z(Z_SGA) + off), g0, g1);
-        *(u32x4*)((bf16_t*)(F.ws + WS_AATT) + off) = pack8(a0 * g0, a1 * g1);
+        wt_store16(F.ws, (bf16_t*)(F.ws + WS_AATT) + off, pack8(a0 * g0, a1 * g1));
     }
     __syncthreads();
 }
@@ -945,7 +1013,7 @@
         for (int ww = 0; ww < 8; ++ww) { a0 += *(const LAS f32x4*)(O + (ww * 4 + t) * 256 + c8); a1 += *(const LAS f32x4*)(O + (ww * 4 + t) * 256 + c8 + 4); }
         const size_t off = (size_t)(MP + 4 * b + t) * DM + 256 * h + c8;
         f32x4 g0, g1; unpack8(*(const u32x4*)(F.z(Z_SGA) + off), g0, g1);
-        *(u32x4*)((bf16_t*)(F.ws + WS_AATT) + off) = pack8(a0 * g0, a1 * g1);
+        wt_store16(F.ws, (bf16_t*)(F.ws + WS_AATT) + off, pack8(a0 * g0, a1 * g1));
     }
     __syncthreads();
 #undef SATT_QK
@@ -969,6 +1037,10 @@
     if (it < 512) satt_item(F, l, it >> 2, it & 3);
 }
 
+__device__ __forceinline__ void st16_wt_ws(unsigned char* ws, const void* p, u32x4 v) {
+    const __amdgpu_buffer_rsrc_t r = __builtin_amdgcn_make_buffer_rsrc(ws, 0, 0x7fffffff, 0x00027000);
+    __builtin_amdgcn_raw_buffer_store_b128(v, r, (int)(unsigned)((const unsigned char*)p - ws), 0, 16);
+}
 struct V8 { f32x4 a, b; };
 __device__ __forceinline__ V8 v8_zero() { V8 r; r.a = (f32x4){0.f, 0.f, 0.f, 0.f}; r.b = r.a; return r; }
 __device__ __forceinline__ V8 ld_bf8(const bf16_t* p) { V8 r; unpack8(*(const u32x4*)p, r.a, r.b); return r; }
@@ -1016,7 +1088,7 @@
         for (int k = 0; k < 4; ++k) {
             V8 bs; unpack8(bw[k], bs.a, bs.b);
             const f32x4 y0 = w0.a * u[k].a + w1.a * u[k + 1].a + w2.a * u[k + 2].a, y1 = w0.b * u[k].b + w1.b * u[k + 1].b + w2.b * u[k + 2].b;
-            *(u32x4*)(AC + (size_t)(r0 + k) * DM) = pack8(bs.a * y0, bs.b * y1);
+            st16_wt_ws(F.ws, AC + (size_t)(r0 + k) * DM, pack8(bs.a * y0, bs.b * y1));
         }
     }
     {
@@ -1045,7 +1117,8 @@
             const V8 tk = gettok(W - 1 + k);
             const int cnt = PROMPT ? ((t0 + k + 1 < W) ? (t0 + k + 1) : W) : W;
             const float inv = 1.0f / (float)cnt;
-            *(u32x4*)(MX + (size_t)(r0 + k) * DM) = pack8(s.a * inv - tk.a, s.b * inv - tk.b);
+            if constexpr (PROMPT) *(u32x4*)(MX + (size_t)(r0 + k) * DM) = pack8(s.a * inv - tk.a, s.b * inv - tk.b);
+            else st16_wt_ws(F.ws, MX + (size_t)(r0 + k) * DM, pack8(s.a * inv - tk.a, s.b * inv - tk.b));
             if (k < 3) { const V8 xo = (k == 0) ? x0 : (k == 1 ? x1 : x2), xn = gettok(W + k); s.a += xn.a - xo.a; s.b += xn.b - xo.b; }
         }
     }
@@ -1092,7 +1165,7 @@
         const int g = n0 >> 8;
         const f32x4 ps = *(const f32x4*)(F.in[I_PSCALE] + (size_t)l * DM + col), sg = ld_bf4(F.z(Z_SGP) + off);
         const f32x4 acc = small_tile<256>(F, (const bf16_t*)(F.ws + WS_MIX) + (size_t)r0 * DM + 256 * g, DM, (const bf16_t*)(F.ws + WS_PW) + (((size_t)l * 4 + g) * 256 + (n0 & 255)) * 256, 256, lane);
-        st_bf4((bf16_t*)(F.ws + WS_APOOL) + off, acc * ps * sg);
+        { const f32x4 o4 = acc * ps * sg; u32x2 w2; w2.x = cvt_pk_bf16(o4[0], o4[1]); w2.y = cvt_pk_bf16(o4[2], o4[3]); wt_store8(F.ws, (bf16_t*)(F.ws + WS_APOOL) + off, w2); }
     }
 }
 constexpr int SS_PITCH = 144, SS_SLAB = 96 * SS_PITCH;
@@ -1143,7 +1216,7 @@
 #define SMALL_STAGE_IDS() const int w = F.wave; LAS unsigned char* wl = F.lds + w * SS_SLAB; \
     const unsigned wo = (unsigned)((lane >> 3) * SS_PITCH + (lane & 7) * 16), ro = (unsigned)(fr * SS_PITCH + fq * 16); \
     const size_t lrow = (size_t)(lane >> 3) * DM + w * 128 + 8 * (lane & 7)
-__device__ __forceinline__ void small_branches(const Ctx& F, int l) {
+__device__ __forceinline__ void small_branches(const Ctx& F, int l, bool handoff) {
     for (int t = F.c; t < 256; t += F.G) { SMALL_IDS(); SMALL_STAGE_IDS();
         const bf16_t* ap = (const bf16_t*)(F.ws + WS_ACONV) + (size_t)r0 * DM + lrow;
         const bf16_t* bp = (const bf16_t*)(F.ws + WS_WBR) + (((size_t)l * 3) * DM + n0) * DM + lrow;
@@ -1181,11 +1254,18 @@
 #undef SB_A
 #undef SB_B
         const f32x4 s4 = small_reduce(F, tot, lane);
-        st_bf4((bf16_t*)(F.ws + WS_MRG) + off, s4);
-    }
-}
-__device__ __forceinline__ void small_out(const Ctx& F, int l) {
+        if (!handoff) st_bf4((bf16_t*)(F.ws + WS_MRG) + off, s4);
+        else { u32x2 w2; w2.x = cvt_pk_bf16(s4[0], s4[1]); w2.y = cvt_pk_bf16(s4[2], s4[3]); wt_store8(F.ws, (bf16_t*)(F.ws + WS_MRG) + off, w2);
+            asm volatile("s_waitcnt vmcnt(0)" ::: "memory"); __syncthreads();
+            if (F.tid == 0) (void)xb_add((unsigned*)(F.ws + WS_CTL) + CW_MG + 128 * l + 66 + (t >> 5), 1u); }
+    }
+}
+__device__ __forceinline__ void small_out(const Ctx& F, int l, bool fuse_fn, bool handoff) {
     for (int t = F.c; t < 256; t += F.G) { SMALL_IDS(); SMALL_STAGE_IDS();
+        if (handoff) {
+            if (F.tid == 0) { unsigned* mc = (unsigned*)(F.ws + WS_CTL) + CW_MG + 128 * l + 66 + (t >> 5); XB_SPIN(xb_ld(mc) < 32u, (unsigned*)(F.ws + WS_CTL) + CW_BAR); __builtin_amdgcn_fence(__ATOMIC_ACQUIRE, "agent"); }
+            __syncthreads();
+        }
         f32x4 xold;
         xold = ld_bf4((const bf16_t*)(F.ws + WS_XG) + off);
         const bf16_t* ap = (const bf16_t*)(F.ws + WS_MRG) + (size_t)r0 * DM + lrow;
@@ -1203,10 +1283,18 @@
         small_stage_mma(st[1], wl, wo, ro, tot);
         const f32x4 acc = small_reduce(F, tot, lane);
         const f32x4 v = xold + acc;
-        if (l + 1 < DEPTH) st_bf4((bf16_t*)(F.ws + WS_XG) + off, v); else *(f32x4*)(F.out + off) = v;
         float ss = (v[0] * v[0] + v[1] * v[1]) + (v[2] * v[2] + v[3] * v[3]);
         ss += __shfl_xor(ss, 16); ss += __shfl_xor(ss, 32);
         if (fq == 0) __hip_atomic_fetch_add(F.rss(l + 1) + row, ss, __ATOMIC_RELAXED, __HIP_MEMORY_SCOPE_AGENT);
+        if (l + 1 < DEPTH) st_bf4((bf16_t*)(F.ws + WS_XG) + off, v);
+        else if (!fuse_fn) *(f32x4*)(F.out + off) = v;
+        else {
+            asm volatile("s_waitcnt vmcnt(0)" ::: "memory"); __syncthreads();
+            if (F.tid == 0) { unsigned* fc = (unsigned*)(F.ws + WS_CTL) + CW_FN + 66 + (t >> 5); (void)xb_add(fc, 1u); XB_SPIN(xb_ld(fc) < 32u, (unsigned*)(F.ws + WS_CTL) + CW_BAR); }
+            __syncthreads();
+            const float rs = __hip_atomic_load(F.rss(l + 1) + row, __ATOMIC_RELAXED, __HIP_MEMORY_SCOPE_AGENT);
+            *(f32x4*)(F.out + off) = v * rsqrtf(rs * (1.f / DM) + EPS) * *(const f32x4*)(F.in[I_FNG] + col);
+        }
     }
 }
 
@@ -1241,9 +1329,12 @@
                 const int nfull = 3000 % F.G, j = F.c - nfull;
                 if (j >= 0) convert_weights(F, (l + 1) * XI_PER_LAYER, (l + 1) * XI_PER_LAYER + XI_LATE, j * NWAVES + F.wave, (F.G - nfull) * NWAVES);
             }
+            if (l >= 1 && rep == 0) { const int nfull = 3000 % F.G, j = F.c - nfull; if (j >= 0) convert_weights(F, l * XI_PER_LAYER + XI_OWN, (l + 1) * XI_PER_LAYER, j * NWAVES + F.wave, (F.G - nfull) * NWAVES); }
+            if (l + 1 == DEPTH && rep == 0) { const int nfull = 3000 % F.G, j = F.c - nfull; if (j >= 0) pool_state_copy(F, j, F.G - nfull); }
         GRID_BAR();
         }
         for (int rep = 0; rep < (REP_PH == 2 ? 2 : 1); ++rep) {
+            const bool p2_handoff = (F.G == 256) && (REP_PH == 0);
             const int att_pos = (F.c >> 3) % 3;
 #pragma nounroll
             for (int pos = 0; pos < 3; ++pos) {
@@ -1256,39 +1347,64 @@
                     for (int k = 0; k < 4; ++k) { const int rq = 2 * (32 * pm + F.wave + 8 * k) + rqi;
                         if (g == 0) cm_task<2, true>(F, l, rq, c0); else if (g == 1) cm_task<4, true>(F, l, rq, c0); else if (g == 2) cm_task<8, true>(F, l, rq, c0); else cm_task<16, true>(F, l, rq, c0); }
                 }
-                for (int t = F.c; t < 256; t += F.G) {
-                    const int g = (t & 31) >> 3, c0 = 256 * g + 8 * cvl, rq = 2 * (MP / 8 + 8 * (t >> 5) + F.wave) + rqi;
+                if (F.wave == 0) for (int t = F.c; t < 256; t += F.G) {
+                    const int g = (t & 31) >> 3, c0 = 256 * g + 8 * cvl, rq = 2 * (MP / 8 + 8 * (t >> 5) + (t & 7)) + rqi;
                     if (g == 0) cm_task<2, false>(F, l, rq, c0); else if (g == 1) cm_task<4, false>(F, l, rq, c0); else if (g == 2) cm_task<8, false>(F, l, rq, c0); else cm_task<16, false>(F, l, rq, c0);
                 }
             }
             asm volatile("s_waitcnt vmcnt(0)" ::: "memory"); __syncthreads();
+            if (F.tid == 0 && rep == 0) for (int t = F.c; t < 256; t += F.G) (void)xb_add(ctl + CW_SP + 64 * l + (t >> 3), 1u);
+            if (F.tid == 0 && rep == 0) for (int pg = F.c; pg < 256; pg += F.G) (void)xb_add(ctl + CW_P2 + 128 * l + (pg >> 2), 1u);
             }
             if (pos == 1) { {
                 SchedP2 S{F.G, F.c, (const char*)F.z(Z_Q), ws + WS_KB, ws + WS_PS, ws + WS_VT, ws + WS_MIX, ws + WS_PW + (size_t)l * 4 * 256 * 256 * 2};
-                Epi<3> E{F, l};
+                Epi<3> E{F, l, 0, false, p2_handoff};
                 pg8::gemm_phase(F.lds, 256, DM, 256, S, E);
             }
+            if (F.tid == 0) { for (int t = F.c; t < 256; t += F.G) { unsigned* sp = ctl + CW_SP + 64 * l + (t >> 3); XB_SPIN(xb_ld(sp) < 8u, ctl + CW_BAR); }
+                __builtin_amdgcn_fence(__ATOMIC_ACQUIRE, "agent"); }
+            __syncthreads();
             small_pool(F, l);
             }
             }
+            if (p2_handoff) {
+                asm volatile("s_waitcnt vmcnt(0)" ::: "memory"); __syncthreads();
+                if (F.tid == 0) (void)xb_add(ctl + CW_P2 + 128 * l + 100, 1u);
+            } else
         GRID_BAR();
         }
         for (int rep = 0; rep < (REP_PH == 4 ? 2 : 1); ++rep) {
             SchedP3 S{F.G, F.c, ws + WS_ACONV, ws + WS_WBR + (size_t)l * 3 * DM * DM * 2};
-            Epi<4> E{F, l};
+            const bool handoff = (F.G == 256) && (REP_PH == 0);
+            Epi<4> E{F, l, 0, false, handoff};
+            if (handoff) {
+                if (F.tid == 0) { int pm, pn; pg8::tile_remap(F.c, 64, 4, pm, pn); unsigned* pc = ctl + CW_P2 + 128 * l + pm; XB_SPIN(xb_ld(pc) < 12u, ctl + CW_BAR); __builtin_amdgcn_fence(__ATOMIC_ACQUIRE, "agent"); }
+                __syncthreads();
+            }
             pg8::gemm_phase(F.lds, DM, DM, DM, S, E);
-            small_branches(F, l);
+            if (handoff) {
+                if (F.tid == 0) { unsigned* pc = ctl + CW_P2 + 128 * l + 100; XB_SPIN(xb_ld(pc) < (unsigned)F.G, ctl + CW_BAR); __builtin_amdgcn_fence(__ATOMIC_ACQUIRE, "agent"); }
+                __syncthreads();
+            }
+            small_branches(F, l, handoff);
+            if (!handoff)
         GRID_BAR();
         }
         for (int rep = 0; rep < (REP_PH == 5 ? 2 : 1); ++rep) {
             SchedP4 S{F.G, F.c, ws + WS_MRG, ws + WS_WO + (size_t)l * DM * DM * 2};
-            Epi<5> E{F, l, rep};
+            const bool fuse_fn = (F.G == 256) && (REP_PH == 0);
+            Epi<5> E{F, l, rep, fuse_fn};
+            if (fuse_fn) {
+                if (F.tid == 0) { int pm, pn; pg8::tile_remap(F.c, 64, 4, pm, pn); unsigned* mc = ctl + CW_MG + 128 * l + pm; XB_SPIN(xb_ld(mc) < 4u, ctl + CW_BAR); __builtin_amdgcn_fence(__ATOMIC_ACQUIRE, "agent"); }
+                __syncthreads();
+            }
             pg8::gemm_phase(F.lds, DM, DM, DM, S, E);
-            if (rep == 0) small_out(F, l);
+            if (rep == 0) small_out(F, l, fuse_fn, fuse_fn);
+            if (!(fuse_fn && l + 1 == DEPTH))
         GRID_BAR();
         }
     }
-    {
+    if (!((F.G == 256) && (REP_PH == 0))) {
         int lane = F.lane; asm volatile("" : "+v"(lane));
         const int gw = F.vcu * NWAVES + F.wave, NGW = F.G * NWAVES;
         const f32x4* gp = (const f32x4*)F.in[I_FNG] + lane; f32x4 gv[4];
```

Result: faster. 1.333 ms (-4.2%).
